# Optimization experiments

Hardware: AMD Instinct MI355X
Metric: run time of the kernel (lower is better)

## Reference

```python
"""Two-layer hybrid decoder trunk (causal), pre-RMSNorm, plain residual adds, final RMSNorm.

Layer 0 (even): one combined input projection feeds two parallel head groups:
  A = forgetting attention (FoX, 8 heads, data-dependent cumulative log-forget bias, swept in 128-query blocks)
  B = retention (RetNet, 8 heads, multi-scale exponential decay, chunkwise-recurrent form, per-head GroupNorm)
  outputs concatenated, multiplied by a SiLU gate path (Mamba-block style), one output projection.
Layer 1 (odd): native sparse attention (NSA, 16 query heads / 4 KV groups) with compressed, selected-block
  (top-k gathered) and sliding-window branches, each with its own K/V projection, sigmoid-gated sum,
  ALiBi distance penalty in all three branches, SiLU gate path, output projection.
Input x: (BATCH, SEQ, D_MODEL) float32. Output: (BATCH, SEQ, D_MODEL).
"""
import jax, jax.numpy as jnp
from jax import lax
import numpy as np

D_MODEL = 1024
BATCH = 4
SEQ = 8192
DEPTH = 2

HEAD_DIM = 64
FOX_HEADS = 8
RET_HEADS = 8
FOX_WIDTH = FOX_HEADS * HEAD_DIM
RET_WIDTH = RET_HEADS * HEAD_DIM
EVEN_MIX_WIDTH = FOX_WIDTH + RET_WIDTH
FOX_Q_BLOCK = 128
RET_CHUNK = 128
EVEN_SIZES = (FOX_WIDTH, FOX_WIDTH, FOX_WIDTH, FOX_HEADS, RET_WIDTH, RET_WIDTH, RET_WIDTH, EVEN_MIX_WIDTH)
EVEN_IN = sum(EVEN_SIZES)
EVEN_SPLITS = tuple(int(v) for v in np.cumsum(EVEN_SIZES)[:-1])
NSA_HEADS = 16
NSA_KV_GROUPS = 4
NSA_HEADS_PER_GROUP = NSA_HEADS // NSA_KV_GROUPS
NSA_WIDTH = NSA_HEADS * HEAD_DIM
NSA_KV_WIDTH = NSA_KV_GROUPS * HEAD_DIM
N_BRANCH = 3
CMP_BLOCK = 32
CMP_STRIDE = 16
CMP_HIDDEN = 256
SLC_BLOCK = 64
SLC_TOPK = 16
WINDOW = 512
NSA_Q_BLOCK = 64
ODD_SIZES = (NSA_WIDTH,) + (NSA_KV_WIDTH,) * 6 + (NSA_HEADS * N_BRANCH, NSA_WIDTH)
ODD_IN = sum(ODD_SIZES)
ODD_SPLITS = tuple(int(v) for v in np.cumsum(ODD_SIZES)[:-1])

RMS_EPS = 1e-6
GN_EPS = 1e-5
NEG = -1e30
FORCE_BONUS = 1e6


def rms_norm(x, g):
    xf = x.astype(jnp.float32)
    y = xf * lax.rsqrt(jnp.mean(xf * xf, axis=-1, keepdims=True) + RMS_EPS)
    return (y * g.astype(jnp.float32)).astype(x.dtype)


def masked_softmax(s, mask):
    s = jnp.where(mask, s, NEG)
    p = jax.nn.softmax(s, axis=-1)
    return jnp.where(mask, p, 0.0)


def alibi_slopes(n):
    return jnp.asarray(2.0 ** (-8.0 * (np.arange(n) + 1) / n), jnp.float32)


def fox_attention(q, k, v, f_logit):
    B, S, H, d = q.shape
    nb = S // FOX_Q_BLOCK
    scale = d ** -0.5
    c = jnp.cumsum(jax.nn.log_sigmoid(f_logit.astype(jnp.float32)), axis=1)
    c_h = c.transpose(0, 2, 1)
    kh = k.transpose(0, 2, 1, 3)
    vh = v.transpose(0, 2, 1, 3)
    qb = q.reshape(B, nb, FOX_Q_BLOCK, H, d).transpose(1, 0, 3, 2, 4)
    cb = c.reshape(B, nb, FOX_Q_BLOCK, H).transpose(1, 0, 3, 2)
    key_pos = jnp.arange(S)

    def block(args):
        qi, ci, bi = args
        t = bi * FOX_Q_BLOCK + jnp.arange(FOX_Q_BLOCK)
        s = jnp.einsum('bhqd,bhkd->bhqk', qi, kh).astype(jnp.float32) * scale
        s = s + ci[..., None] - c_h[:, :, None, :]
        p = masked_softmax(s, key_pos[None, :] <= t[:, None])
        return jnp.einsum('bhqk,bhkd->bhqd', p.astype(vh.dtype), vh)

    o = lax.map(block, (qb, cb, jnp.arange(nb)))
    return o.transpose(1, 0, 3, 2, 4).reshape(B, S, H, d)


def retention_decays(n_heads, chunk):
    lg = np.log(1.0 - 2.0 ** (-5.0 - np.arange(n_heads)))
    i = np.arange(chunk)
    diff = i[:, None] - i[None, :]
    inner = np.where(diff[None] >= 0, np.exp(lg[:, None, None] * np.maximum(diff, 0)[None]), 0.0)
    cross = np.exp(lg[:, None] * (i[None, :] + 1))
    kdec = np.exp(lg[:, None] * (chunk - 1 - i)[None, :])
    cdec = np.exp(lg * chunk)
    return (jnp.asarray(inner, jnp.float32), jnp.asarray(cross, jnp.float32),
            jnp.asarray(kdec, jnp.float32), jnp.asarray(cdec, jnp.float32))


def retention(q, k, v):
    B, S, H, d = q.shape
    n = S // RET_CHUNK
    inner, cross, kdec, cdec = retention_decays(H, RET_CHUNK)

    def chunks(a):
        return a.astype(jnp.float32).reshape(B, n, RET_CHUNK, H, d).transpose(1, 0, 3, 2, 4)

    qc, kc, vc = chunks(q), chunks(k) * (d ** -0.5), chunks(v)

    def step(state, xs):
        qi, ki, vi = xs
        a = jnp.einsum('bhid,bhjd->bhij', qi, ki) * inner
        o = jnp.einsum('bhij,bhje->bhie', a, vi) + jnp.einsum('bhid,bhde->bhie', qi, state) * cross[None, :, :, None]
        state = state * cdec[None, :, None, None] + jnp.einsum('bhjd,bhje->bhde', ki * kdec[None, :, :, None], vi)
        return state, o

    _, o = lax.scan(step, jnp.zeros((B, H, d, d), jnp.float32), (qc, kc, vc))
    o = o.transpose(1, 0, 3, 2, 4).reshape(B, S, H, d)
    mu = jnp.mean(o, axis=-1, keepdims=True)
    var = jnp.mean(jnp.square(o - mu), axis=-1, keepdims=True)
    return ((o - mu) * lax.rsqrt(var + GN_EPS)).reshape(B, S, H * d)


def even_layer(x, norm_g, w_in, b_f, gn_g, w_out):
    B, S, _ = x.shape
    h = rms_norm(x, norm_g)
    u = h @ w_in
    q_f, k_f, v_f, f_l, q_r, k_r, v_r, z = jnp.split(u, EVEN_SPLITS, axis=-1)
    hd = lambda a, n: a.reshape(B, S, n, HEAD_DIM)
    o_f = fox_attention(hd(q_f, FOX_HEADS), hd(k_f, FOX_HEADS), hd(v_f, FOX_HEADS), f_l + b_f)
    o_f = o_f.reshape(B, S, FOX_WIDTH)
    o_r = (retention(hd(q_r, RET_HEADS), hd(k_r, RET_HEADS), hd(v_r, RET_HEADS)) * gn_g).astype(x.dtype)
    y = jnp.concatenate([o_f, o_r], axis=-1) * jax.nn.silu(z)
    return x + y @ w_out


def compress_blocks(a, idx, pe, w1, w2):
    B = a.shape[0]
    nc, l = idx.shape
    ab = a[:, idx] + pe[None, None, :, None, :]
    ab = ab.transpose(0, 1, 3, 2, 4).reshape(B, nc, NSA_KV_GROUPS, l * HEAD_DIM)
    return jax.nn.silu(ab @ w1) @ w2


def nsa_attention(q, kc, vc, ks, vs, kw, vw, gate_logit, pe_k, pe_v, wk1, wk2, wv1, wv2):
    B, S, H, d = q.shape
    G, Hg, QB = NSA_KV_GROUPS, NSA_HEADS_PER_GROUP, NSA_Q_BLOCK
    scale = d ** -0.5
    dtype = q.dtype
    nc = (S - CMP_BLOCK) // CMP_STRIDE + 1
    idx = np.arange(nc)[:, None] * CMP_STRIDE + np.arange(CMP_BLOCK)[None, :]
    cmp_end = jnp.asarray(idx[:, -1], jnp.int32)
    k_cmp = compress_blocks(kc, idx, pe_k, wk1, wk2)
    v_cmp = compress_blocks(vc, idx, pe_v, wv1, wv2)
    ns = S // SLC_BLOCK
    topk = min(SLC_TOPK, ns)
    c0 = np.arange(nc)[:, None] * CMP_STRIDE
    s0 = np.arange(ns)[None, :] * SLC_BLOCK
    overlap = np.clip(np.minimum(c0 + CMP_BLOCK, s0 + SLC_BLOCK) - np.maximum(c0, s0), 0, None)
    cmp_to_slc = jnp.asarray(overlap / CMP_STRIDE, jnp.float32)
    slopes = alibi_slopes(H).reshape(G, Hg)[None, :, :, None, None]
    ks_g = ks.transpose(0, 2, 1, 3)
    vs_g = vs.transpose(0, 2, 1, 3)
    kw_pad = jnp.pad(kw, ((0, 0), (WINDOW, 0), (0, 0), (0, 0)))
    vw_pad = jnp.pad(vw, ((0, 0), (WINDOW, 0), (0, 0), (0, 0)))
    nqb = S // QB
    qb = q.reshape(B, nqb, QB, G, Hg, d).transpose(1, 0, 2, 3, 4, 5)
    gb = gate_logit.reshape(B, nqb, QB, G, Hg, N_BRANCH).transpose(1, 0, 2, 3, 4, 5)
    b_idx = jnp.arange(B)[:, None, None, None]
    g_idx = jnp.arange(G)[None, :, None, None]
    blk = jnp.arange(ns)

    def block(args):
        qi, gi, bi = args
        t = bi * QB + jnp.arange(QB)
        s = jnp.einsum('bqghd,bcgd->bghqc', qi, k_cmp).astype(jnp.float32) * scale
        s = s - slopes * (t[:, None] - cmp_end[None, :]).astype(jnp.float32)
        p_cmp = masked_softmax(s, cmp_end[None, :] <= t[:, None])
        o_cmp = jnp.einsum('bghqc,bcgd->bqghd', p_cmp.astype(dtype), v_cmp)
        imp = p_cmp.sum(axis=2) @ cmp_to_slc
        cur = t // SLC_BLOCK
        valid = blk[None, :] * SLC_BLOCK <= t[:, None]
        forced = (blk[None, :] == 0) | (blk[None, :] == cur[:, None]) | (blk[None, :] == cur[:, None] - 1)
        score = jnp.where(valid, imp + jnp.where(forced, FORCE_BONUS, 0.0), NEG)
        _, sel = lax.top_k(score, topk)
        tok = (sel[..., None] * SLC_BLOCK + jnp.arange(SLC_BLOCK)).reshape(B, G, QB, topk * SLC_BLOCK)
        k_sel = ks_g[b_idx, g_idx, tok]
        v_sel = vs_g[b_idx, g_idx, tok]
        s = jnp.einsum('bqghd,bgqld->bghql', qi, k_sel).astype(jnp.float32) * scale
        s = s - slopes * (t[None, None, :, None] - tok).astype(jnp.float32)[:, :, None]
        p = masked_softmax(s, (tok <= t[None, None, :, None])[:, :, None])
        o_slc = jnp.einsum('bghql,bgqld->bqghd', p.astype(dtype), v_sel)
        start = bi * QB
        k_win = lax.dynamic_slice_in_dim(kw_pad, start, QB + WINDOW, axis=1)
        v_win = lax.dynamic_slice_in_dim(vw_pad, start, QB + WINDOW, axis=1)
        sp = start - WINDOW + jnp.arange(QB + WINDOW)
        wmask = (sp[None, :] <= t[:, None]) & (sp[None, :] > t[:, None] - WINDOW) & (sp[None, :] >= 0)
        s = jnp.einsum('bqghd,bkgd->bghqk', qi, k_win).astype(jnp.float32) * scale
        s = s - slopes * (t[:, None] - sp[None, :]).astype(jnp.float32)
        p = masked_softmax(s, wmask)
        o_win = jnp.einsum('bghqk,bkgd->bqghd', p.astype(dtype), v_win)
        g = jax.nn.sigmoid(gi.astype(jnp.float32)).astype(dtype)
        return g[..., 0:1] * o_cmp + g[..., 1:2] * o_slc + g[..., 2:3] * o_win

    o = lax.map(block, (qb, gb, jnp.arange(nqb)))
    return o.transpose(1, 0, 2, 3, 4, 5).reshape(B, S, H * d)


def odd_layer(x, norm_g, w_in, b_gate, pe_k, pe_v, wk1, wk2, wv1, wv2, w_out):
    B, S, _ = x.shape
    h = rms_norm(x, norm_g)
    u = h @ w_in
    q, kc, vc, ks, vs, kw, vw, gl, z = jnp.split(u, ODD_SPLITS, axis=-1)
    kv = lambda a: a.reshape(B, S, NSA_KV_GROUPS, HEAD_DIM)
    gl = (gl + b_gate).reshape(B, S, NSA_HEADS, N_BRANCH)
    o = nsa_attention(q.reshape(B, S, NSA_HEADS, HEAD_DIM), kv(kc), kv(vc), kv(ks), kv(vs), kv(kw), kv(vw),
                      gl, pe_k, pe_v, wk1, wk2, wv1, wv2)
    return x + (o * jax.nn.silu(z)) @ w_out


def setup_inputs(seed: int = 0) -> dict:
    key = jax.random.key(seed)
    ks = jax.random.split(key, 24)
    ne = (DEPTH + 1) // 2
    no = DEPTH // 2
    nrm = lambda k, shape, sc: jax.random.normal(k, shape, jnp.float32) * sc
    fan_cmp = CMP_BLOCK * HEAD_DIM
    return {
        "x": nrm(ks[0], (BATCH, SEQ, D_MODEL), 1.0),
        "even_norm_g": 1.0 + nrm(ks[1], (ne, D_MODEL), 0.05),
        "even_w_in": nrm(ks[2], (ne, D_MODEL, EVEN_IN), D_MODEL ** -0.5),
        "even_b_f": 1.0 + nrm(ks[3], (ne, FOX_HEADS), 0.1),
        "even_gn_g": 1.0 + nrm(ks[4], (ne, RET_WIDTH), 0.05),
        "even_w_out": nrm(ks[5], (ne, EVEN_MIX_WIDTH, D_MODEL), EVEN_MIX_WIDTH ** -0.5),
        "odd_norm_g": 1.0 + nrm(ks[6], (no, D_MODEL), 0.05),
        "odd_w_in": nrm(ks[7], (no, D_MODEL, ODD_IN), D_MODEL ** -0.5),
        "odd_b_gate": nrm(ks[8], (no, NSA_HEADS * N_BRANCH), 0.1),
        "odd_pe_k": nrm(ks[9], (no, CMP_BLOCK, HEAD_DIM), 0.1),
        "odd_pe_v": nrm(ks[10], (no, CMP_BLOCK, HEAD_DIM), 0.1),
        "odd_wk1": nrm(ks[11], (no, fan_cmp, CMP_HIDDEN), fan_cmp ** -0.5),
        "odd_wk2": nrm(ks[12], (no, CMP_HIDDEN, HEAD_DIM), CMP_HIDDEN ** -0.5),
        "odd_wv1": nrm(ks[13], (no, fan_cmp, CMP_HIDDEN), fan_cmp ** -0.5),
        "odd_wv2": nrm(ks[14], (no, CMP_HIDDEN, HEAD_DIM), CMP_HIDDEN ** -0.5),
        "odd_w_out": nrm(ks[15], (no, NSA_WIDTH, D_MODEL), NSA_WIDTH ** -0.5),
        "final_g": 1.0 + nrm(ks[16], (D_MODEL,), 0.05),
    }


def reference(x, even_norm_g, even_w_in, even_b_f, even_gn_g, even_w_out,
              odd_norm_g, odd_w_in, odd_b_gate, odd_pe_k, odd_pe_v, odd_wk1, odd_wk2, odd_wv1, odd_wv2, odd_w_out,
              final_g):
    for layer in range(DEPTH):
        i = layer // 2
        if layer % 2 == 0:
            x = even_layer(x, even_norm_g[i], even_w_in[i], even_b_f[i], even_gn_g[i], even_w_out[i])
        else:
            x = odd_layer(x, odd_norm_g[i], odd_w_in[i], odd_b_gate[i], odd_pe_k[i], odd_pe_v[i],
                          odd_wk1[i], odd_wk2[i], odd_wv1[i], odd_wv2[i], odd_w_out[i])
    return rms_norm(x, final_g)
```

## Files before the change

kernel.hip:

```cpp
#include <hip/hip_runtime.h>
#include <hip/hip_cooperative_groups.h>
#include <stdint.h>
#include <stdio.h>
namespace cg = cooperative_groups;

typedef unsigned short u16;
typedef short bf16x8 __attribute__((ext_vector_type(8)));
typedef short bf16x4 __attribute__((ext_vector_type(4)));
typedef float f32x4 __attribute__((ext_vector_type(4)));

#ifndef ONE_LAUNCH
#define ONE_LAUNCH 1
#endif

#define MTOK 32768
#define SEQ 8192
#define DM 1024
#define LDQ 3072
#define LOG2E 1.4426950408889634f
#define TS 72
#define IMPS 132
#define LDS_BYTES 147520
#define NTHR 512
#define NWAVE 8
#define NPHASE 13

#define MiB (1024ull * 1024ull)
#define WS_HBF   (0ull)
#define WS_DS    (0ull)
#define WS_ST    (32ull * MiB)
#define WS_QK    (64ull * MiB)
#define WS_VT    (256ull * MiB)
#define WS_Y     (352ull * MiB)
#define WS_WT0   (416ull * MiB)
#define WS_WT1   (WS_WT0 + 4352ull * 1024 * 2)
#define WS_WO0   (WS_WT1 + 3840ull * 1024 * 2)
#define WS_WO1   (WS_WO0 + 1024ull * 1024 * 2)
#define WS_W1K   (WS_WO1 + 1024ull * 1024 * 2)
#define WS_W1V   (WS_W1K + 256ull * 2048 * 2)
#define WS_W2K   (WS_W1V + 256ull * 2048 * 2)
#define WS_W2V   (WS_W2K + 256ull * 256 * 2)
#define WS_FLOG  (440ull * MiB)
#define WS_CFOX  (441ull * MiB)
#define WS_GL    (442ull * MiB)
#define WS_HC    (448ull * MiB)
#define WS_KCMP  (456ull * MiB)
#define WS_VCMPT (457ull * MiB)
#define WS_PEP   (458ull * MiB)
#define WS_PEB   (WS_PEP + 65536ull)
#define WS_KMAX  (WS_PEB + 4096ull)
#define WS_SSQ   (459ull * MiB)
#define WS_BAR   (460ull * MiB)

struct Params {
  const float *x, *e_ng, *e_win, *e_bf, *e_gn, *e_wout;
  const float *o_ng, *o_win, *o_bg, *o_pek, *o_pev, *o_wk1, *o_wk2, *o_wv1, *o_wv2, *o_wout, *fin_g;
  float* out;
  unsigned char* ws;
  int ph_lo, ph_hi, coop, pad;
};

typedef __bf16 bf16v2 __attribute__((ext_vector_type(2)));
typedef float f32v2 __attribute__((ext_vector_type(2)));
__device__ __forceinline__ uint32_t pack2(float a, float b) {
  f32v2 v = {a, b};
  bf16v2 r = __builtin_convertvector(v, bf16v2);
  return *(uint32_t*)&r;
}
__device__ __forceinline__ u16 f2bf(float f) { return (u16)(pack2(f, 0.f) & 0xffffu); }
__device__ __forceinline__ float bf2f(u16 h) { return __uint_as_float(((uint32_t)h) << 16); }
__device__ __forceinline__ float ex2(float x) { return __builtin_amdgcn_exp2f(x); }
__device__ __forceinline__ float silu_f(float z) { return z * __builtin_amdgcn_rcpf(1.f + ex2(-z * LOG2E)); }
__device__ __forceinline__ float sigmoid_f(float z) { return __builtin_amdgcn_rcpf(1.f + ex2(-z * LOG2E)); }

__device__ __forceinline__ int opq(int v) { asm volatile("" : "+v"(v)); return v; }
__device__ __forceinline__ int opqs(int v) { asm volatile("" : "+s"(v)); return v; }
#define TIDX opq(p.pad * 64 + (int)__lane_id())
#define BIDX opqs((int)blockIdx.x)
template <int N> __device__ __forceinline__ int dpp_ror_i(int v) { return __builtin_amdgcn_mov_dpp(v, 0x120 + N, 0xf, 0xf, false); }
template <int N> __device__ __forceinline__ float dpp_ror_f(float v) { return __builtin_bit_cast(float, __builtin_amdgcn_mov_dpp(__builtin_bit_cast(int, v), 0x120 + N, 0xf, 0xf, false)); }
__device__ __forceinline__ int dpp_xor1_i(int v) { return __builtin_amdgcn_mov_dpp(v, 0xB1, 0xf, 0xf, false); }
__device__ __forceinline__ int dpp_xor2_i(int v) { return __builtin_amdgcn_mov_dpp(v, 0x4E, 0xf, 0xf, false); }
#define MFMA(a, b, c) __builtin_amdgcn_mfma_f32_16x16x32_bf16((a), (b), (c), 0, 0, 0)

__device__ __forceinline__ void rms_rows(const Params& p, const float* __restrict__ x, const float* __restrict__ g, u16* __restrict__ h) {
  const int lane = TIDX & 63, wave = TIDX >> 6;
  for (int row = BIDX * NWAVE + wave; row < MTOK; row += gridDim.x * NWAVE) {
    const float4* xr = (const float4*)(x + (size_t)row * DM);
    float4 v[4];
    float ss = 0.f;
#pragma unroll
    for (int i = 0; i < 4; ++i) {
      v[i] = xr[lane + 64 * i];
      ss += v[i].x * v[i].x + v[i].y * v[i].y + v[i].z * v[i].z + v[i].w * v[i].w;
    }
#pragma unroll
    for (int o = 32; o >= 1; o >>= 1) ss += __shfl_xor(ss, o);
    const float rstd = rsqrtf(ss * (1.f / DM) + 1e-6f);
#pragma unroll
    for (int i = 0; i < 4; ++i) {
      float4 gg = ((const float4*)g)[lane + 64 * i];
      uint2 o;
      o.x = pack2(v[i].x * rstd * gg.x, v[i].y * rstd * gg.y);
      o.y = pack2(v[i].z * rstd * gg.z, v[i].w * rstd * gg.w);
      *(uint2*)(h + (size_t)row * DM + (lane + 64 * i) * 4) = o;
    }
  }
}

__device__ __forceinline__ void rms_rows_fl(const Params& p, float* ldsf) {
  const float* __restrict__ x = p.x; const float* __restrict__ g = p.e_ng;
  u16* __restrict__ h = (u16*)(p.ws + WS_HBF);
  float* __restrict__ fl = (float*)(p.ws + WS_FLOG);
  const int tid = TIDX, lane = tid & 63, wave = tid >> 6;
  for (int i = tid; i < 8 * DM; i += NTHR) { const int j = i >> 10, k = i & 1023; ldsf[i] = g[k] * p.e_win[(size_t)k * 4104 + 1536 + j]; }
  __syncthreads();
  for (int row = BIDX * NWAVE + wave; row < MTOK; row += gridDim.x * NWAVE) {
    const float4* xr = (const float4*)(x + (size_t)row * DM);
    float4 v[4];
    float ss = 0.f;
#pragma unroll
    for (int i = 0; i < 4; ++i) {
      v[i] = xr[lane + 64 * i];
      ss += v[i].x * v[i].x + v[i].y * v[i].y + v[i].z * v[i].z + v[i].w * v[i].w;
    }
#pragma unroll
    for (int o = 32; o >= 1; o >>= 1) ss += __shfl_xor(ss, o);
    const float rstd = rsqrtf(ss * (1.f / DM) + 1e-6f);
#pragma unroll
    for (int i = 0; i < 4; ++i) {
      float4 gg = ((const float4*)g)[lane + 64 * i];
      uint2 o;
      o.x = pack2(v[i].x * rstd * gg.x, v[i].y * rstd * gg.y);
      o.y = pack2(v[i].z * rstd * gg.z, v[i].w * rstd * gg.w);
      *(uint2*)(h + (size_t)row * DM + (lane + 64 * i) * 4) = o;
    }
    float myf = 0.f;
#pragma unroll
    for (int j = 0; j < 8; ++j) {
      float d = 0.f;
#pragma unroll
      for (int i = 0; i < 4; ++i) {
        const float4 w4 = *(const float4*)(ldsf + j * DM + (lane + 64 * i) * 4);
        d += v[i].x * w4.x + v[i].y * w4.y + v[i].z * w4.z + v[i].w * w4.w;
      }
#pragma unroll
      for (int o = 32; o >= 1; o >>= 1) d += __shfl_xor(d, o);
      if (lane == j) myf = d * rstd;
    }
    if (lane < 8) fl[(size_t)row * 8 + lane] = myf;
  }
}

__device__ __forceinline__ int map_col(int MAP, int n) {
  if (MAP == 0) {
    if (n < 1024) return n;
    if (n < 2048) return n + 520;
    if (n < 3072) return n + 1032;
    if (n < 3584) return n - 2048;
    if (n < 4096) return n - 1016;
    if (n < 4104) return n - 2560;
    return -1;
  } else if (MAP == 1) {
    if (n < 1792) return n;
    if (n < 2048) return n + 256;
    if (n < 3072) return n + 560;
    if (n < 3328) return n - 1280;
    if (n < 3584) return n - 1024;
    if (n < 3632) return n - 1024;
    return -1;
  } else if (MAP == 2) {
    return n;
  }
  return n;
}

__device__ __forceinline__ void conv_t(const Params& p, u16* __restrict__ dst, const float* __restrict__ src, int K, int nsrc, int ndst, int MAP) {
  const int total = ndst * (K >> 3);
  for (int id = BIDX * NTHR + TIDX; id < total; id += gridDim.x * NTHR) {
    const int n = id % ndst, kc = id / ndst;
    const int sc = map_col(MAP, n);
    const bool okc = (sc >= 0 && sc < nsrc);
    const int scc = okc ? sc : 0;
    float v[8];
#pragma unroll
    for (int i = 0; i < 8; ++i) v[i] = src[(size_t)(kc * 8 + i) * nsrc + scc];
#pragma unroll
    for (int i = 0; i < 8; ++i) v[i] = okc ? v[i] : 0.f;
    uint4 o;
    o.x = pack2(v[0], v[1]); o.y = pack2(v[2], v[3]); o.z = pack2(v[4], v[5]); o.w = pack2(v[6], v[7]);
    *(uint4*)(dst + (size_t)n * K + kc * 8) = o;
  }
}

__device__ __forceinline__ void pe_partial(const Params& p) {
  float* part = (float*)(p.ws + WS_PEP);
  for (int task = BIDX; task < 32; task += gridDim.x) {
    const int kv = task >> 4, kc = task & 15, n = TIDX;
    if (n >= 256) continue;
    const float* pe = kv ? p.o_pev : p.o_pek;
    const float* w1 = kv ? p.o_wv1 : p.o_wk1;
    float acc = 0.f;
#pragma unroll 16
    for (int k = kc * 128; k < kc * 128 + 128; ++k) acc += pe[k] * w1[(size_t)k * 256 + n];
    part[(kv * 16 + kc) * 256 + n] = acc;
  }
}

#define GST (512 * TS)
template <bool swapped>
__device__ __forceinline__ void gemm_compute(const u16* cur, f32x4 (&acc)[8][4], int wpa, int wpb, int l16, int gk) {
  const u16* sA = cur + (wpa * 128 + l16) * TS + gk * 8;
  const u16* sB = cur + (256 + wpb * 64 + l16) * TS + gk * 8;
#pragma unroll 1
  for (int kk = 0; kk < 2; ++kk) {
    bf16x8 fa[8], fb[4];
#pragma unroll
    for (int i = 0; i < 8; ++i) fa[i] = *(const bf16x8*)(sA + i * 16 * TS + kk * 32);
#pragma unroll
    for (int j = 0; j < 4; ++j) fb[j] = *(const bf16x8*)(sB + j * 16 * TS + kk * 32);
    if (swapped) {
#pragma unroll
      for (int i = 0; i < 8; ++i)
#pragma unroll
        for (int j = 0; j < 4; ++j) acc[i][j] = MFMA(fb[j], fa[i], acc[i][j]);
    } else {
#pragma unroll
      for (int i = 0; i < 8; ++i)
#pragma unroll
        for (int j = 0; j < 4; ++j) acc[i][j] = MFMA(fa[i], fb[j], acc[i][j]);
    }
  }
}
template <bool swapped>
__device__ __forceinline__ void gemm_mainloop(const Params& p, const u16* __restrict__ Ab, const uint32_t (&pa)[4], const u16* __restrict__ Bb,
                                              const uint32_t (&pb)[4], int a_kstride, int nk,
                                              u16* lds, f32x4 (&acc)[8][4],
                                              bool primed = false, const u16* __restrict__ Abn = nullptr, const u16* __restrict__ Bbn = nullptr) {
  const int tid = TIDX, lane = tid & 63, wave = tid >> 6;
  const int l16 = lane & 15, gk = lane >> 4;
  const int wpa = wave >> 2, wpb = wave & 3;
  const int woff = (tid >> 3) * TS + (tid & 7) * 8;
  uint4 ra0, ra1, ra2, ra3, rb0, rb1, rb2, rb3;
#define G_LD(kidx) { const u16* Ap_ = Ab + (size_t)(kidx) * a_kstride; const u16* Bp_ = Bb + (size_t)(kidx) * 64;   \
    ra0 = *(const uint4*)(Ap_ + pa[0]); ra1 = *(const uint4*)(Ap_ + pa[1]); ra2 = *(const uint4*)(Ap_ + pa[2]); ra3 = *(const uint4*)(Ap_ + pa[3]); \
    rb0 = *(const uint4*)(Bp_ + pb[0]); rb1 = *(const uint4*)(Bp_ + pb[1]); rb2 = *(const uint4*)(Bp_ + pb[2]); rb3 = *(const uint4*)(Bp_ + pb[3]); }
#define G_ST(D) { u16* D_ = (D) + woff;                                                                               \
    *(uint4*)(D_) = ra0; *(uint4*)(D_ + 64 * TS) = ra1; *(uint4*)(D_ + 128 * TS) = ra2; *(uint4*)(D_ + 192 * TS) = ra3;  \
    *(uint4*)(D_ + 256 * TS) = rb0; *(uint4*)(D_ + 320 * TS) = rb1; *(uint4*)(D_ + 384 * TS) = rb2; *(uint4*)(D_ + 448 * TS) = rb3; }
  if (!primed) {
    G_LD(0)
    __syncthreads();
    G_ST(lds)
    __syncthreads();
  }
#pragma unroll
  for (int i = 0; i < 8; ++i)
#pragma unroll
    for (int j = 0; j < 4; ++j) acc[i][j] = (f32x4){0.f, 0.f, 0.f, 0.f};
#pragma unroll 1
  for (int ks = 0; ks < nk; ++ks) {
    const bool last = (ks + 1 == nk);
    const bool more = !last || (Abn != nullptr);
    if (more) {
      if (!last) G_LD(ks + 1)
      else { const u16* Ab = Abn; const u16* Bb = Bbn; G_LD(0) }
    }
    gemm_compute<swapped>(lds + (ks & 1) * GST, acc, wpa, wpb, l16, gk);
    if (more) G_ST(lds + ((ks + 1) & 1) * GST)
    __syncthreads();
  }
#undef G_LD
#undef G_ST
}
#define GEMM_OFFS(rowstrideA, rowstrideB)                                   \
  uint32_t pa[4], pb[4];                                                    \
  _Pragma("unroll") for (int i = 0; i < 4; ++i) {                           \
    pa[i] = (uint32_t)((tid >> 3) + 64 * i) * (rowstrideA) + (tid & 7) * 8; \
    pb[i] = (uint32_t)((tid >> 3) + 64 * i) * (rowstrideB) + (tid & 7) * 8; \
  }

__device__ __forceinline__ void gemm_inproj(const Params& p, int layer, u16* lds, int part) {
  const u16* A = (const u16*)(p.ws + WS_HBF);
  const u16* Bt = (const u16*)(p.ws + (layer ? WS_WT1 : WS_WT0));
  u16* QK = (u16*)(p.ws + WS_QK);
  u16* VT = (u16*)(p.ws + WS_VT);
  float* F = (float*)(p.ws + (layer ? WS_GL : WS_FLOG));
  const int NT = layer ? 14 : 16;
  const int seg_trans_end = layer ? 28 : 32;
  const int nvalidF = layer ? 48 : 8, ldf = layer ? 48 : 8;
  const int tid = TIDX, lane = tid & 63, wave = tid >> 6, l16 = lane & 15, gk = lane >> 4;
  const int wpa = wave >> 2, wpb = wave & 3;
  const int bid = BIDX;
  int xcd = bid & 7, nloc = (int)gridDim.x >> 3, lrank = bid >> 3;
  { const uint4 cw = *(const uint4*)((const unsigned char*)lds + 147456);
    const int c0 = __builtin_amdgcn_readfirstlane((int)cw.x), c1 = __builtin_amdgcn_readfirstlane((int)cw.y);
    const int c2 = __builtin_amdgcn_readfirstlane((int)cw.z), c3 = __builtin_amdgcn_readfirstlane((int)cw.w);
    if (c1 == 8 && c0 * 8 == (int)gridDim.x) { xcd = c3; lrank = c2; } }
  const int qbeg = part ? bid - 64 : lrank, qend = part ? (bid >= 64 ? 128 : -(1 << 20)) : 16 * NT, qstep = part ? (int)gridDim.x - 64 : nloc;
  bool primed = false;
  for (int q = qbeg; q < qend; q += qstep) {
    const int mt = part ? q : xcd * 16 + q / NT, nt = part ? NT : q % NT;
    const int m0 = mt * 256, n0 = nt * 256;
    const int qn = q + qstep;
    const bool has_next = (part == 0) && (qn < qend);
    const u16* Abn = has_next ? A + (size_t)((xcd * 16 + qn / NT) * 256) * DM : nullptr;
    const u16* Bbn = has_next ? Bt + (size_t)((qn % NT) * 256) * DM : nullptr;
    const int mw = m0 + wpa * 128, nw = n0 + wpb * 64;
    const int seg = nw >> 7;
    int mode;
    if (seg < 24) mode = (layer == 0 && seg >= 12 && seg < 16) ? 2 : 0;
    else if (seg < seg_trans_end) mode = 1;
    else if (seg == seg_trans_end) mode = 3;
    else mode = 4;
    const int seg0 = nt * 2;
    const bool swapped = !((seg0 >= 24 && seg0 < seg_trans_end) || (layer == 0 && seg0 >= 12 && seg0 < 16));
    GEMM_OFFS(DM, DM)
    f32x4 acc[8][4];
    if (swapped) gemm_mainloop<true>(p, A + (size_t)m0 * DM, pa, Bt + (size_t)n0 * DM, pb, 64, 16, lds, acc, primed, Abn, Bbn);
    else gemm_mainloop<false>(p, A + (size_t)m0 * DM, pa, Bt + (size_t)n0 * DM, pb, 64, 16, lds, acc, primed, Abn, Bbn);
    primed = has_next;
    const float* ssq_g = (const float*)(p.ws + WS_SSQ);
    const bool tile_normal = (nt < 12) && !(layer == 0 && nt >= 6 && nt < 8);
    if (tile_normal) {
      u16* stg = lds + GST;
      const int ES = 264;
#pragma unroll 1
      for (int half = 0; half < 2; ++half) {
        __syncthreads();
        if (wpa == half) {
#pragma unroll
          for (int i = 0; i < 8; ++i) {
            const float rs = layer ? rsqrtf(ssq_g[mw + i * 16 + l16] * (1.f / DM) + 1e-6f) : 1.f;
#pragma unroll
            for (int j = 0; j < 4; ++j) {
              uint2 o; o.x = pack2(acc[i][j][0] * rs, acc[i][j][1] * rs); o.y = pack2(acc[i][j][2] * rs, acc[i][j][3] * rs);
              *(uint2*)(stg + (i * 16 + l16) * ES + wpb * 64 + j * 16 + gk * 4) = o;
            }
          }
        }
        __syncthreads();
#pragma unroll
        for (int c = 0; c < 8; ++c) {
          const int idx = tid + NTHR * c, row = idx >> 5, ch = idx & 31;
          const uint4 v = *(const uint4*)(stg + row * ES + ch * 8);
          *(uint4*)(QK + (size_t)(m0 + half * 128 + row) * LDQ + n0 + ch * 8) = v;
        }
      }
      __syncthreads();
    } else if (mode == 0 || mode == 3) {
#pragma unroll
      for (int i = 0; i < 8; ++i) {
        const int m = mw + i * 16 + l16;
        const float rs = layer ? rsqrtf(ssq_g[m] * (1.f / DM) + 1e-6f) : 1.f;
#pragma unroll
        for (int j = 0; j < 4; ++j) {
          const int n = nw + j * 16 + gk * 4;
          const float a0 = acc[i][j][0] * rs, a1 = acc[i][j][1] * rs, a2 = acc[i][j][2] * rs, a3 = acc[i][j][3] * rs;
          if (mode == 0) {
            uint2 o; o.x = pack2(a0, a1); o.y = pack2(a2, a3);
            *(uint2*)(QK + (size_t)m * LDQ + n) = o;
          } else {
            const int nn = n - seg * 128;
            if (nn < nvalidF) *(float4*)(F + (size_t)m * ldf + nn) = (float4){a0, a1, a2, a3};
          }
        }
      }
    } else if (mode == 1 || mode == 2) {
#pragma unroll
      for (int i = 0; i < 8; ++i) {
        const int m = mw + i * 16 + gk * 4;
        float rs0 = 1.f, rs1 = 1.f, rs2 = 1.f, rs3 = 1.f;
        if (layer) {
          const float4 q4 = *(const float4*)(ssq_g + m);
          rs0 = rsqrtf(q4.x * (1.f / DM) + 1e-6f); rs1 = rsqrtf(q4.y * (1.f / DM) + 1e-6f);
          rs2 = rsqrtf(q4.z * (1.f / DM) + 1e-6f); rs3 = rsqrtf(q4.w * (1.f / DM) + 1e-6f);
        }
#pragma unroll
        for (int j = 0; j < 4; ++j) {
          const int n = nw + j * 16 + l16;
          const float a0 = acc[i][j][0] * rs0, a1 = acc[i][j][1] * rs1, a2 = acc[i][j][2] * rs2, a3 = acc[i][j][3] * rs3;
          if (mode == 1) {
            const int trow = n - 3072;
            uint2 o; o.x = pack2(a0, a1); o.y = pack2(a2, a3);
            *(uint2*)(VT + (size_t)trow * MTOK + m) = o;
          } else {
            const int trow = n - 512;
            const int h = (nw - 1536) >> 6;
            const float lg2 = log1pf(-exp2f(-5.f - (float)h)) * LOG2E;
            const float lane_dec = 0.125f * ex2(lg2 * (float)(127 - gk * 4));
            QK[(size_t)(m + 0) * LDQ + n] = f2bf(a0); QK[(size_t)(m + 1) * LDQ + n] = f2bf(a1);
            QK[(size_t)(m + 2) * LDQ + n] = f2bf(a2); QK[(size_t)(m + 3) * LDQ + n] = f2bf(a3);
            const float s0 = a0 * lane_dec * ex2(lg2 * (float)(-(i * 16 + 0))), s1 = a1 * lane_dec * ex2(lg2 * (float)(-(i * 16 + 1)));
            const float s2 = a2 * lane_dec * ex2(lg2 * (float)(-(i * 16 + 2))), s3 = a3 * lane_dec * ex2(lg2 * (float)(-(i * 16 + 3)));
            uint2 o; o.x = pack2(s0, s1); o.y = pack2(s2, s3);
            *(uint2*)(VT + (size_t)trow * MTOK + m) = o;
          }
        }
      }
    }
  }
}

__device__ __forceinline__ void gemm_outproj(const Params& p, int layer, u16* lds) {
  const u16* A = (const u16*)(p.ws + WS_Y);
  const u16* Bt = (const u16*)(p.ws + (layer ? WS_WO1 : WS_WO0));
  const float* res = layer ? p.out : p.x;
  float* out = p.out;
  u16* hb_out = (u16*)(p.ws + WS_HBF);
  float* ssq_g = (float*)(p.ws + WS_SSQ);
  const int tid = TIDX, lane = tid & 63, wave = tid >> 6, l16 = lane & 15, gk = lane >> 4;
  const int wpa = wave >> 2, wpb = wave & 3;
  const int bid = BIDX;
  int xcd = bid & 7, nloc = (int)gridDim.x >> 3, lrank = bid >> 3;
  { const uint4 cw = *(const uint4*)((const unsigned char*)lds + 147456);
    const int c0 = __builtin_amdgcn_readfirstlane((int)cw.x), c1 = __builtin_amdgcn_readfirstlane((int)cw.y);
    const int c2 = __builtin_amdgcn_readfirstlane((int)cw.z), c3 = __builtin_amdgcn_readfirstlane((int)cw.w);
    if (c1 == 8 && c0 * 8 == (int)gridDim.x) { xcd = c3; lrank = c2; } }
  bool primed = false;
  for (int q = lrank; q < 16 * 4; q += nloc) {
    const int mt = xcd * 16 + (q >> 2), nt = q & 3;
    const int m0 = mt * 256, n0 = nt * 256;
    const int qn = q + nloc;
    const bool has_next = qn < 16 * 4;
    const u16* Abn = has_next ? A + (size_t)((xcd * 16 + (qn >> 2)) * 256) * DM : nullptr;
    const u16* Bbn = has_next ? Bt + (size_t)((qn & 3) * 256) * DM : nullptr;
    GEMM_OFFS(DM, DM)
    f32x4 acc[8][4];
    gemm_mainloop<true>(p, A + (size_t)m0 * DM, pa, Bt + (size_t)n0 * DM, pb, 64, 16, lds, acc, primed, Abn, Bbn);
    primed = has_next;
    const int tid2 = TIDX, lane2 = tid2 & 63, wave2 = tid2 >> 6, l16b = lane2 & 15, gkb = lane2 >> 4;
    const int mw = m0 + (wave2 >> 2) * 128, nw = n0 + (wave2 & 3) * 64;
#pragma unroll
    for (int i = 0; i < 8; ++i) {
      const int m = mw + i * 16 + l16b;
      float sq = 0.f;
#pragma unroll
      for (int j = 0; j < 4; ++j) {
        const int n = nw + j * 16 + gkb * 4;
        const float4 r = *(const float4*)(res + (size_t)m * DM + n);
        const float4 v = (float4){r.x + acc[i][j][0], r.y + acc[i][j][1], r.z + acc[i][j][2], r.w + acc[i][j][3]};
        *(float4*)(out + (size_t)m * DM + n) = v;
        if (layer == 0) {
          const float4 gg = *(const float4*)(p.o_ng + n);
          uint2 hb; hb.x = pack2(v.x * gg.x, v.y * gg.y); hb.y = pack2(v.z * gg.z, v.w * gg.w);
          *(uint2*)(hb_out + (size_t)m * DM + n) = hb;
          sq += v.x * v.x + v.y * v.y + v.z * v.z + v.w * v.w;
        }
      }
      if (layer == 0) {
        sq += __shfl_xor(sq, 16); sq += __shfl_xor(sq, 32);
        if (gkb == 0) atomicAdd(ssq_g + m, sq);
      }
    }
  }
}

__device__ __forceinline__ void gemm_cmp2_tile(const Params& p, u16* lds, int kv, int mt) {
  const int tid = TIDX, lane = tid & 63, wave = tid >> 6, l16 = lane & 15, gk = lane >> 4;
  const int wpa = wave >> 2, wpb = wave & 3;
  {
    const int m0 = mt * 256;
    const u16* A = (const u16*)(p.ws + WS_HC) + (size_t)kv * 8192 * 256;
    const u16* Bt = (const u16*)(p.ws + (kv ? WS_W2V : WS_W2K));
    GEMM_OFFS(256, 256)
    f32x4 acc[8][4];
    const bool swapped = (kv == 0);
    if (swapped) gemm_mainloop<true>(p, A + (size_t)m0 * 256, pa, Bt, pb, 64, 4, lds, acc);
    else gemm_mainloop<false>(p, A + (size_t)m0 * 256, pa, Bt, pb, 64, 4, lds, acc);
    const int mw = m0 + wpa * 128, nw = wpb * 64;
    if (swapped) {
      u16* kc_ = (u16*)(p.ws + WS_KCMP);
#pragma unroll
      for (int i = 0; i < 8; ++i)
#pragma unroll
        for (int j = 0; j < 4; ++j) {
          const int n = nw + j * 16 + gk * 4;
          const int m = mw + i * 16 + l16;
          if (n < 64) {
            uint2 o; o.x = pack2(acc[i][j][0], acc[i][j][1]); o.y = pack2(acc[i][j][2], acc[i][j][3]);
            *(uint2*)(kc_ + (size_t)m * 64 + n) = o;
          }
        }
      if (wpb == 0) {
        float mxn = 0.f;
#pragma unroll
        for (int i = 0; i < 8; ++i) {
          float ss = 0.f;
#pragma unroll
          for (int j = 0; j < 4; ++j) ss += acc[i][j][0] * acc[i][j][0] + acc[i][j][1] * acc[i][j][1] + acc[i][j][2] * acc[i][j][2] + acc[i][j][3] * acc[i][j][3];
          ss += __shfl_xor(ss, 16); ss += __shfl_xor(ss, 32);
          mxn = fmaxf(mxn, ss);
        }
#pragma unroll
        for (int o2 = 1; o2 <= 8; o2 <<= 1) mxn = fmaxf(mxn, __shfl_xor(mxn, o2));
        if (lane == 0) atomicMax((uint32_t*)(p.ws + WS_KMAX) + 16 + ((mw >> 9) & 3), __float_as_uint(mxn));
      }
    } else {
      u16* vt = (u16*)(p.ws + WS_VCMPT);
#pragma unroll
      for (int i = 0; i < 8; ++i)
#pragma unroll
        for (int j = 0; j < 4; ++j) {
          const int m = mw + i * 16 + gk * 4;
          const int n = nw + j * 16 + l16;
          if (n < 64) {
            uint2 o; o.x = pack2(acc[i][j][0], acc[i][j][1]); o.y = pack2(acc[i][j][2], acc[i][j][3]);
            *(uint2*)(vt + (size_t)(m >> 9) * 32768 + (size_t)n * 512 + (m & 511)) = o;
          }
        }
    }
  }
}

__device__ __forceinline__ void gemm_cmp1(const Params& p, u16* lds) {
  const u16* U = (const u16*)(p.ws + WS_QK);
  const float* peb = (const float*)(p.ws + WS_PEB);
  const int tid = TIDX, lane = tid & 63, wave = tid >> 6, l16 = lane & 15, gk = lane >> 4;
  const int wpa = wave >> 2, wpb = wave & 3;
  for (int tile = BIDX; tile < 64; tile += gridDim.x) {
    const int kv = tile >> 5, mt = tile & 31;
    const int m0 = mt * 256;
    const u16* Bt = (const u16*)(p.ws + (kv ? WS_W1V : WS_W1K));
    u16* Hc = (u16*)(p.ws + WS_HC) + (size_t)kv * 8192 * 256;
    uint32_t pa[4], pb[4];
#pragma unroll
    for (int i = 0; i < 4; ++i) {
      const int row = (tid >> 3) + 64 * i, kc = tid & 7;
      const int r = m0 + row, bg = r >> 9, cc = r & 511, b = bg >> 2, g = bg & 3;
      int tok0 = cc * 16; if (tok0 > SEQ - 32) tok0 = SEQ - 32;
      pa[i] = (uint32_t)(b * SEQ + tok0) * LDQ + 1024 + kv * 256 + g * 64 + kc * 8;
      pb[i] = (uint32_t)row * 2048 + kc * 8;
    }
    f32x4 acc[8][4];
    gemm_mainloop<true>(p, U, pa, Bt, pb, LDQ, 32, lds, acc);
    const int tid2 = TIDX, lane2 = tid2 & 63, wave2 = tid2 >> 6;
    const int mw = m0 + (wave2 >> 2) * 128, nw = (wave2 & 3) * 64;
#pragma unroll
    for (int i = 0; i < 8; ++i)
#pragma unroll
      for (int j = 0; j < 4; ++j) {
        const int n = nw + j * 16 + (lane2 >> 4) * 4;
        const int m = mw + i * 16 + (lane2 & 15);
        const float4 bb = *(const float4*)(peb + kv * 256 + n);
        float v0 = silu_f(acc[i][j][0] + bb.x), v1 = silu_f(acc[i][j][1] + bb.y);
        float v2 = silu_f(acc[i][j][2] + bb.z), v3 = silu_f(acc[i][j][3] + bb.w);
        if ((m & 511) == 511) { v0 = v1 = v2 = v3 = 0.f; }
        uint2 o; o.x = pack2(v0, v1); o.y = pack2(v2, v3);
        *(uint2*)(Hc + (size_t)m * 256 + n) = o;
      }
    __threadfence_block();
    __syncthreads();
    gemm_cmp2_tile(p, lds, kv, mt);
  }
}

#define TILE_LD(R, src, stride) { R##0 = *(const uint4*)((src) + (long)(tid >> 3) * (stride) + (tid & 7) * 8); }
#define TILE_ST(dst, R) { *(uint4*)((dst) + (tid >> 3) * TS + (tid & 7) * 8) = R##0; }
#define VPOS(c) ((((c) >> 2) * 32) + ((2 * ((c) & 1)) * 8) + ((((c) & 3) >> 1) * 4))
#define TILE_STV_(dst, val) { const int c_ = tid & 7; u16* d_ = (dst) + (tid >> 3) * TS + VPOS(c_); \
    *(uint2*)(d_) = make_uint2((val).x, (val).y); *(uint2*)(d_ + 8) = make_uint2((val).z, (val).w); }
#define TILE_STV(dst, R) TILE_STV_(dst, R##0)
__device__ __forceinline__ void qk_tile(const u16* sK, const bf16x8 (&q)[2], f32x4 (&s)[4], int l16, int gk) {
#pragma unroll
  for (int kt = 0; kt < 4; ++kt) s[kt] = (f32x4){0.f, 0.f, 0.f, 0.f};
#pragma unroll
  for (int ks = 0; ks < 2; ++ks)
#pragma unroll
    for (int kt = 0; kt < 4; ++kt) {
      bf16x8 kf = *(const bf16x8*)(sK + (kt * 16 + l16) * TS + ks * 32 + gk * 8);
      s[kt] = MFMA(kf, q[ks], s[kt]);
    }
}
__device__ __forceinline__ void pv_tile(const u16* sV, const float (&pp)[4][4], f32x4 (&o)[4], int l16, int gk) {
  bf16x8 pf[2];
#pragma unroll
  for (int ks2 = 0; ks2 < 2; ++ks2) {
    uint4 t;
    t.x = pack2(pp[2 * ks2][0], pp[2 * ks2][1]); t.y = pack2(pp[2 * ks2][2], pp[2 * ks2][3]);
    t.z = pack2(pp[2 * ks2 + 1][0], pp[2 * ks2 + 1][1]); t.w = pack2(pp[2 * ks2 + 1][2], pp[2 * ks2 + 1][3]);
    pf[ks2] = *(bf16x8*)&t;
  }
#pragma unroll
  for (int dt = 0; dt < 4; ++dt)
#pragma unroll
    for (int ks2 = 0; ks2 < 2; ++ks2) {
      const bf16x8 vf = *(const bf16x8*)(sV + (dt * 16 + l16) * TS + ks2 * 32 + gk * 8);
      o[dt] = MFMA(vf, pf[ks2], o[dt]);
    }
}

__device__ __forceinline__ void fox_phase(const Params& p, u16* lds) {
  const u16* QK = (const u16*)(p.ws + WS_QK);
  const u16* VT = (const u16*)(p.ws + WS_VT);
  const float* cf = (const float*)(p.ws + WS_CFOX);
  u16* Y = (u16*)(p.ws + WS_Y);
  const int tid = TIDX, lane = tid & 63, w = tid >> 6, l16 = lane & 15, gk = lane >> 4;
  const float scale2 = 0.125f * LOG2E;
  for (int unit = BIDX; unit < 2048; unit += gridDim.x) {
    const int bh = unit & 31, qblk = 63 - (unit >> 5), b = bh >> 3, h = bh & 7;
    const int tq0 = qblk * 128 + w * 16;
    const int t = tq0 + l16;
    const float* cfr = cf + (size_t)bh * SEQ;
    bf16x8 q[2];
#pragma unroll
    for (int ks = 0; ks < 2; ++ks) q[ks] = *(const bf16x8*)(QK + (size_t)(b * SEQ + t) * LDQ + h * 64 + ks * 32 + gk * 8);
    const float cq2 = cfr[t] * LOG2E;
    f32x4 o[4];
    float m = -1e30f, l = 0.f;
#pragma unroll
    for (int dt = 0; dt < 4; ++dt) o[dt] = (f32x4){0.f, 0.f, 0.f, 0.f};
    const int ntiles = qblk * 2 + 2;
    const int iw = qblk * 2 + (w >> 2);
    const u16* ksrc = QK + (size_t)(b * SEQ) * LDQ + 512 + h * 64;
    const u16* vsrc = VT + (size_t)(h * 64) * MTOK + (size_t)b * SEQ;
    float qs = 0.f;
#pragma unroll
    for (int ks = 0; ks < 2; ++ks)
#pragma unroll
      for (int e = 0; e < 8; ++e) { const float v = bf2f((u16)q[ks][e]); qs += v * v; }
    qs += __shfl_xor(qs, 16); qs += __shfl_xor(qs, 32);
#pragma unroll
    for (int o2 = 1; o2 <= 8; o2 <<= 1) qs = fmaxf(qs, __shfl_xor(qs, o2));
    float* red = (float*)(lds + 256 * TS);
    if (lane == 0) red[w] = qs;
    __syncthreads();
    float qmax2 = red[0];
#pragma unroll
    for (int i = 1; i < NWAVE; ++i) qmax2 = fmaxf(qmax2, red[i]);
    const float kmax2 = __uint_as_float(((const uint32_t*)(p.ws + WS_KMAX))[h]);
    const float T2 = 2.f * scale2 * sqrtf(qmax2 * kmax2) * 1.001f + 48.f;
    const float cfirst2 = cfr[qblk * 128] * LOG2E;
    int i_lo = 0;
    for (int base = qblk * 2 - 1; base >= 0; base -= 64) {
      const int ti = base - lane;
      bool skip = false;
      if (ti >= 0) skip = (cfirst2 - cfr[ti * 64 + 63] * LOG2E) < -T2;
      const unsigned long long bal = __ballot(skip);
      if (bal) { i_lo = base - (int)__builtin_ctzll(bal) + 1; break; }
    }
    uint4 rk0, rv0;
    TILE_LD(rk, ksrc + (size_t)i_lo * 64 * LDQ, LDQ); TILE_LD(rv, vsrc + i_lo * 64, MTOK);
    TILE_ST(lds + (i_lo & 1) * (128 * TS), rk); TILE_STV(lds + (i_lo & 1) * (128 * TS) + 64 * TS, rv);
    __syncthreads();
    for (int i = i_lo; i < ntiles; ++i) {
      u16* cur = lds + (i & 1) * (128 * TS);
      const bool more = (i + 1 < ntiles);
      if (more) { TILE_LD(rk, ksrc + (size_t)(i + 1) * 64 * LDQ, LDQ); TILE_LD(rv, vsrc + (i + 1) * 64, MTOK); }
      if (i <= iw) {
        const int s0 = i * 64;
        const bool diag = (i == iw);
        f32x4 s[4];
        qk_tile(cur, q, s, l16, gk);
        float xv[4][4];
        float mx = -1e30f;
#pragma unroll
        for (int kt = 0; kt < 4; ++kt) {
          const float4 c4 = *(const float4*)(cfr + s0 + kt * 16 + gk * 4);
          const float ck[4] = {c4.x, c4.y, c4.z, c4.w};
#pragma unroll
          for (int r = 0; r < 4; ++r) {
            float v = fmaf(s[kt][r], scale2, cq2 - ck[r] * LOG2E);
            if (diag && (s0 + kt * 16 + gk * 4 + r > t)) v = -1e30f;
            xv[kt][r] = v; mx = fmaxf(mx, v);
          }
        }
        mx = fmaxf(mx, __shfl_xor(mx, 16)); mx = fmaxf(mx, __shfl_xor(mx, 32));
        const float mnew = fmaxf(m, mx);
        const float alpha = ex2(m - mnew);
        m = mnew;
        const float muse = fmaxf(mnew, -1e20f);
        float rs = 0.f;
#pragma unroll
        for (int kt = 0; kt < 4; ++kt)
#pragma unroll
          for (int r = 0; r < 4; ++r) { xv[kt][r] = ex2(xv[kt][r] - muse); rs += xv[kt][r]; }
        l = l * alpha + rs;
#pragma unroll
        for (int dt = 0; dt < 4; ++dt) o[dt] *= alpha;
        pv_tile(cur + 64 * TS, xv, o, l16, gk);
      }
      if (more) { u16* nxt = lds + ((i + 1) & 1) * (128 * TS); TILE_ST(nxt, rk); TILE_STV(nxt + 64 * TS, rv); }
      __syncthreads();
    }
    {
      float lt = l; lt += __shfl_xor(lt, 16); lt += __shfl_xor(lt, 32);
      const float inv = lt > 0.f ? 1.f / lt : 0.f;
      const size_t mrow = (size_t)(b * SEQ + t);
#pragma unroll
      for (int dt = 0; dt < 4; ++dt) {
        const int col = h * 64 + dt * 16 + gk * 4;
        const uint2 zz = *(const uint2*)(QK + mrow * LDQ + 2048 + col);
        const float z0 = bf2f(zz.x & 0xffff), z1 = bf2f(zz.x >> 16), z2 = bf2f(zz.y & 0xffff), z3 = bf2f(zz.y >> 16);
        uint2 ov;
        ov.x = pack2(o[dt][0] * inv * silu_f(z0), o[dt][1] * inv * silu_f(z1));
        ov.y = pack2(o[dt][2] * inv * silu_f(z2), o[dt][3] * inv * silu_f(z3));
        *(uint2*)(Y + mrow * DM + col) = ov;
      }
    }
  }
}

__device__ __forceinline__ void fox_knorm(const Params& p) {
  const u16* QK = (const u16*)(p.ws + WS_QK);
  uint32_t* km = (uint32_t*)(p.ws + WS_KMAX);
  const int tid = TIDX, lane = tid & 63, wave = tid >> 6;
  float mx = 0.f;
  for (int row = BIDX * NWAVE + wave; row < MTOK; row += gridDim.x * NWAVE) {
    const uint4 v = *(const uint4*)(QK + (size_t)row * LDQ + 512 + lane * 8);
    const float a0 = bf2f(v.x & 0xffff), a1 = bf2f(v.x >> 16), a2 = bf2f(v.y & 0xffff), a3 = bf2f(v.y >> 16);
    const float a4 = bf2f(v.z & 0xffff), a5 = bf2f(v.z >> 16), a6 = bf2f(v.w & 0xffff), a7 = bf2f(v.w >> 16);
    float ss = a0 * a0 + a1 * a1 + a2 * a2 + a3 * a3 + a4 * a4 + a5 * a5 + a6 * a6 + a7 * a7;
    ss += __shfl_xor(ss, 1); ss += __shfl_xor(ss, 2); ss += __shfl_xor(ss, 4);
    mx = fmaxf(mx, ss);
  }
  if ((lane & 7) == 0) atomicMax(&km[lane >> 3], __float_as_uint(mx));
}

__device__ __forceinline__ void fox_scan(const Params& p, float* ldsf) {
  const float* fl = (const float*)(p.ws + WS_FLOG);
  float* cf = (float*)(p.ws + WS_CFOX);
  double* sd = (double*)ldsf;
  const int tid = TIDX;
  for (int bh = BIDX; bh < 32; bh += gridDim.x) {
    const int b = bh >> 3, h = bh & 7;
    const float bf = p.e_bf[h];
    float ls[16];
    double sum = 0.0;
#pragma unroll
    for (int i = 0; i < 16; ++i) {
      const float xx = fl[(size_t)(b * SEQ + tid * 16 + i) * 8 + h] + bf;
      ls[i] = fminf(xx, 0.f) - log1pf(__expf(-fabsf(xx)));
      sum += (double)ls[i];
    }
    __syncthreads();
    sd[tid] = sum;
    __syncthreads();
    double pre = 0.0;
    for (int j = 0; j < tid; ++j) pre += sd[j];
#pragma unroll
    for (int i = 0; i < 16; ++i) { pre += (double)ls[i]; cf[(size_t)bh * SEQ + tid * 16 + i] = (float)pre; }
  }
}

__device__ __forceinline__ void ret_stepA(const Params& p) {
  const u16* VT = (const u16*)(p.ws + WS_VT);
  float* dS = (float*)(p.ws + WS_DS);
  const int tid_ = TIDX, lane = tid_ & 63, w8 = tid_ >> 6, w = w8 & 3, l16 = lane & 15, gk = lane >> 4;
  for (int u2 = BIDX; u2 < 1024; u2 += gridDim.x) {
    const int u = u2 * 2 + (w8 >> 2);
    const int bh = u >> 6, n = u & 63, b = bh >> 3, h = bh & 7;
    const size_t mcol = (size_t)b * SEQ + n * 128;
    f32x4 acc[4];
#pragma unroll
    for (int dt = 0; dt < 4; ++dt) acc[dt] = (f32x4){0.f, 0.f, 0.f, 0.f};
#pragma unroll
    for (int ks = 0; ks < 4; ++ks) {
      bf16x8 af = *(const bf16x8*)(VT + (size_t)(512 + h * 64 + w * 16 + l16) * MTOK + mcol + ks * 32 + gk * 8);
#pragma unroll
      for (int dt = 0; dt < 4; ++dt) {
        bf16x8 bfr = *(const bf16x8*)(VT + (size_t)(1024 + h * 64 + dt * 16 + l16) * MTOK + mcol + ks * 32 + gk * 8);
        acc[dt] = MFMA(af, bfr, acc[dt]);
      }
    }
#pragma unroll
    for (int dt = 0; dt < 4; ++dt)
#pragma unroll
      for (int r = 0; r < 4; ++r) dS[(size_t)u * 4096 + (w * 16 + gk * 4 + r) * 64 + dt * 16 + l16] = acc[dt][r];
  }
}
__device__ __forceinline__ void ret_stepB(const Params& p) {
  const float* dS = (const float*)(p.ws + WS_DS);
  u16* st = (u16*)(p.ws + WS_ST);
  for (int idx = BIDX * NTHR + TIDX; idx < 32 * 4096; idx += gridDim.x * NTHR) {
    const int bh = idx >> 12, ed = idx & 4095, h = bh & 7;
    const float cdec = __expf(log1pf(-exp2f(-5.f - (float)h)) * 128.f);
    float s = 0.f;
#pragma unroll 1
    for (int n0 = 0; n0 < 64; n0 += 16) {
      float d[16];
#pragma unroll
      for (int k = 0; k < 16; ++k) d[k] = dS[(size_t)(bh * 64 + n0 + k) * 4096 + ed];
#pragma unroll
      for (int k = 0; k < 16; ++k) {
        st[(size_t)(bh * 64 + n0 + k) * 4096 + ed] = f2bf(s);
        s = s * cdec + d[k];
      }
    }
  }
}
__device__ __forceinline__ void ret_stepC(const Params& p, u16* lds) {
  const u16* QK = (const u16*)(p.ws + WS_QK);
  const u16* VT = (const u16*)(p.ws + WS_VT);
  const u16* st = (const u16*)(p.ws + WS_ST);
  u16* Y = (u16*)(p.ws + WS_Y);
  const int tid = TIDX, lane = tid & 63, w = tid >> 6, l16 = lane & 15, gk = lane >> 4;
  for (int u = BIDX; u < 2048; u += gridDim.x) {
    const int bh = u >> 6, n = u & 63, b = bh >> 3, h = bh & 7;
    const size_t m0 = (size_t)b * SEQ + n * 128;
    const float lg2 = log1pf(-exp2f(-5.f - (float)h)) * LOG2E;
    __syncthreads();
    {
      uint4 r0;
      TILE_LD(r, QK + m0 * LDQ + 1536 + h * 64, LDQ); TILE_ST(lds, r);
      TILE_LD(r, VT + (size_t)(512 + h * 64) * MTOK + m0, MTOK); TILE_STV(lds + 64 * TS, r);
      TILE_LD(r, QK + (m0 + 64) * LDQ + 1536 + h * 64, LDQ); TILE_ST(lds + 128 * TS, r);
      TILE_LD(r, VT + (size_t)(512 + h * 64) * MTOK + m0 + 64, MTOK); TILE_STV(lds + 192 * TS, r);
      TILE_LD(r, st + (size_t)u * 4096, 64); TILE_ST(lds + 256 * TS, r);
    }
    __syncthreads();
    const int iq = 16 * w + l16;
    const size_t mrow = m0 + iq;
    bf16x8 q[2];
#pragma unroll
    for (int ks = 0; ks < 2; ++ks) q[ks] = *(const bf16x8*)(QK + mrow * LDQ + 1024 + h * 64 + ks * 32 + gk * 8);
    f32x4 o[4];
#pragma unroll
    for (int dt = 0; dt < 4; ++dt) o[dt] = (f32x4){0.f, 0.f, 0.f, 0.f};
#pragma unroll
    for (int dt = 0; dt < 4; ++dt)
#pragma unroll
      for (int ks = 0; ks < 2; ++ks) {
        bf16x8 sf = *(const bf16x8*)(lds + 256 * TS + (dt * 16 + l16) * TS + ks * 32 + gk * 8);
        o[dt] = MFMA(sf, q[ks], o[dt]);
      }
    const float cross = ex2(lg2 * (float)(iq + 1));
#pragma unroll
    for (int dt = 0; dt < 4; ++dt) o[dt] *= cross;
#pragma unroll
    for (int k64 = 0; k64 < 2; ++k64) {
      if (k64 * 64 <= 16 * w + 15) {
        f32x4 s[4];
        qk_tile(lds + k64 * 128 * TS, q, s, l16, gk);
        float pp[4][4];
#pragma unroll
        for (int kt = 0; kt < 4; ++kt)
#pragma unroll
          for (int r = 0; r < 4; ++r) {
            const int j = k64 * 64 + kt * 16 + gk * 4 + r;
            pp[kt][r] = (j <= iq) ? s[kt][r] * 0.125f * ex2(lg2 * (float)(iq - j)) : 0.f;
          }
        pv_tile(lds + k64 * 128 * TS + 64 * TS, pp, o, l16, gk);
      }
    }
    float sm = 0.f;
#pragma unroll
    for (int dt = 0; dt < 4; ++dt) sm += o[dt][0] + o[dt][1] + o[dt][2] + o[dt][3];
    sm += __shfl_xor(sm, 16); sm += __shfl_xor(sm, 32);
    const float mu = sm * (1.f / 64.f);
    float vs = 0.f;
#pragma unroll
    for (int dt = 0; dt < 4; ++dt)
#pragma unroll
      for (int r = 0; r < 4; ++r) { const float d = o[dt][r] - mu; vs += d * d; }
    vs += __shfl_xor(vs, 16); vs += __shfl_xor(vs, 32);
    const float rstd = rsqrtf(vs * (1.f / 64.f) + 1e-5f);
#pragma unroll
    for (int dt = 0; dt < 4; ++dt) {
      const int col = h * 64 + dt * 16 + gk * 4;
      const float4 gg = *(const float4*)(p.e_gn + col);
      const uint2 zz = *(const uint2*)(QK + mrow * LDQ + 2048 + 512 + col);
      const float z0 = bf2f(zz.x & 0xffff), z1 = bf2f(zz.x >> 16), z2 = bf2f(zz.y & 0xffff), z3 = bf2f(zz.y >> 16);
      uint2 ov;
      ov.x = pack2((o[dt][0] - mu) * rstd * gg.x * silu_f(z0), (o[dt][1] - mu) * rstd * gg.y * silu_f(z1));
      ov.y = pack2((o[dt][2] - mu) * rstd * gg.z * silu_f(z2), (o[dt][3] - mu) * rstd * gg.w * silu_f(z3));
      *(uint2*)(Y + mrow * DM + 512 + col) = ov;
    }
  }
}

__device__ __forceinline__ void nsa_tile_interior(const u16* sK, const u16* sV, const bf16x8 (&q)[2], f32x4 (&acc)[4],
                                                  float& m, float& l, float slope2, const float (&sk)[16],
                                                  int t, int pos0, bool lanesel, int lane, bool fixm) {
  const int l16 = lane & 15, gk = lane >> 4;
  const float scale2 = 0.125f * LOG2E;
  f32x4 s[4];
  qk_tile(sK, q, s, l16, gk);
  const float c0 = fmaf(-slope2, (float)(t - pos0 - gk * 4), lanesel ? 0.f : -1e30f);
  float xv[4][4];
  float mx = -1e30f;
#pragma unroll
  for (int kt = 0; kt < 4; ++kt)
#pragma unroll
    for (int r = 0; r < 4; ++r) { xv[kt][r] = fmaf(s[kt][r], scale2, sk[kt * 4 + r]); mx = fmaxf(mx, xv[kt][r]); }
  if (fixm) {
    const float offf = c0 - m;
    float rsf = 0.f;
#pragma unroll
    for (int kt = 0; kt < 4; ++kt)
#pragma unroll
      for (int r = 0; r < 4; ++r) { xv[kt][r] = ex2(xv[kt][r] + offf); rsf += xv[kt][r]; }
    l += rsf;
    pv_tile(sV, xv, acc, l16, gk);
    return;
  }
  mx += c0;
  mx = fmaxf(mx, __shfl_xor(mx, 16)); mx = fmaxf(mx, __shfl_xor(mx, 32));
  const float mnew = fmaxf(m, mx);
  const float alpha = ex2(m - mnew);
  m = mnew;
  const float off = c0 - fmaxf(mnew, -1e20f);
  float rs = 0.f;
#pragma unroll
  for (int kt = 0; kt < 4; ++kt)
#pragma unroll
    for (int r = 0; r < 4; ++r) { xv[kt][r] = ex2(xv[kt][r] + off); rs += xv[kt][r]; }
  l = l * alpha + rs;
  if (__any(alpha != 1.f)) {
#pragma unroll
    for (int dt = 0; dt < 4; ++dt) acc[dt] *= alpha;
  }
  pv_tile(sV, xv, acc, l16, gk);
}
template <int BR>
__device__ __forceinline__ void nsa_tile(const u16* sK, const u16* sV, const bf16x8 (&q)[2], f32x4 (&acc)[4],
                                         float& m, float& l, float slope2, float gmul,
                                         int t, int pos0, int pstride, int wl, bool lanesel,
                                         float* imp_row, int jbase, float& carry, int lane, float* imp_scale = nullptr, bool fixm = false) {
  const int l16 = lane & 15, gk = lane >> 4;
  const float scale2 = 0.125f * LOG2E;
  const unsigned wle = lanesel ? (unsigned)wl : 0u;
  f32x4 s[4];
  qk_tile(sK, q, s, l16, gk);
  float xv[4][4];
  float mx = -1e30f;
#pragma unroll
  for (int kt = 0; kt < 4; ++kt)
#pragma unroll
    for (int r = 0; r < 4; ++r) {
      const int dist = t - (pos0 + (kt * 16 + gk * 4 + r) * pstride);
      const float pen = ((unsigned)dist < wle) ? 0.f : -1e30f;
      const float v = fmaf(s[kt][r], scale2, fmaf(-slope2, (float)dist, pen));
      xv[kt][r] = v; mx = fmaxf(mx, v);
    }
  if (BR == 2 && fixm) {
    float rsf = 0.f;
#pragma unroll
    for (int kt = 0; kt < 4; ++kt)
#pragma unroll
      for (int r = 0; r < 4; ++r) { xv[kt][r] = ex2(xv[kt][r] - m); rsf += xv[kt][r]; }
    l += rsf;
    pv_tile(sV, xv, acc, l16, gk);
    return;
  }
  if (BR != 1) {
    mx = fmaxf(mx, __shfl_xor(mx, 16)); mx = fmaxf(mx, __shfl_xor(mx, 32));
    const float mnew = fmaxf(m, mx);
    const float alpha = ex2(m - mnew);
    m = mnew;
    const float muse = fmaxf(mnew, -1e20f);
    float rs = 0.f;
#pragma unroll
    for (int kt = 0; kt < 4; ++kt)
#pragma unroll
      for (int r = 0; r < 4; ++r) { xv[kt][r] = ex2(xv[kt][r] - muse); rs += xv[kt][r]; }
    l = l * alpha + rs;
    if (BR == 2 || BR == 3) {
#pragma unroll
      for (int dt = 0; dt < 4; ++dt) acc[dt] *= alpha;
    }
    if (BR == 3) {
      float p3[4];
#pragma unroll
      for (int kt = 0; kt < 4; ++kt) {
        p3[kt] = xv[kt][3];
        imp_row[jbase + kt * 4 + gk] = 2.f * (xv[kt][0] + xv[kt][1] + xv[kt][2]) + xv[kt][3];
      }
      const int srcl = (lane + 48) & 63;
      const float carry_s = carry * alpha;
#pragma unroll
      for (int kt = 0; kt < 4; ++kt) {
        const float same = __shfl(p3[kt], srcl);
        const float prev = __shfl(kt > 0 ? p3[kt > 0 ? kt - 1 : 0] : carry_s, srcl);
        imp_row[jbase + kt * 4 + gk] += (gk == 0) ? prev : same;
      }
      carry = p3[3];
      if (gk == 0) *imp_scale = mnew;
    }
    if (BR == 2 || BR == 3) pv_tile(sV, xv, acc, l16, gk);
  } else {
    const float muse = fmaxf(m, -1e20f);
    float p3[4];
#pragma unroll
    for (int kt = 0; kt < 4; ++kt) {
      float pn[4];
#pragma unroll
      for (int r = 0; r < 4; ++r) { pn[r] = ex2(xv[kt][r] - muse) * l; xv[kt][r] = pn[r] * gmul; }
      p3[kt] = pn[3];
      xv[kt][0] = xv[kt][0];
      imp_row[jbase + kt * 4 + gk] = 2.f * (pn[0] + pn[1] + pn[2]) + pn[3];
    }
    const int srcl = (lane + 48) & 63;
#pragma unroll
    for (int kt = 0; kt < 4; ++kt) {
      const float same = __shfl(p3[kt], srcl);
      const float prev = __shfl(kt > 0 ? p3[kt > 0 ? kt - 1 : 0] : carry, srcl);
      imp_row[jbase + kt * 4 + gk] += (gk == 0) ? prev : same;
    }
    carry = p3[3];
    pv_tile(sV, xv, acc, l16, gk);
  }
}

__device__ __forceinline__ void nsa_phase(const Params& p, u16* lds) {
  const u16* U = (const u16*)(p.ws + WS_QK);
  const u16* VT = (const u16*)(p.ws + WS_VT);
  const u16* KC = (const u16*)(p.ws + WS_KCMP);
  const u16* VC = (const u16*)(p.ws + WS_VCMPT);
  const float* GL = (const float*)(p.ws + WS_GL);
  u16* Y = (u16*)(p.ws + WS_Y);
  float* imp = (float*)(lds + 512 * TS);
  uint32_t* umask = (uint32_t*)(imp + 128 * IMPS);
  int* ulist = (int*)(umask + 4);
  const int tid = TIDX, lane = tid & 63, w = tid >> 6, l16 = lane & 15, gk = lane >> 4;
  const int qt = w & 1, hd = w >> 1;
  uint2* totl = (uint2*)imp + 128 + (size_t)w * 256 + lane;
  const int BIG = 1 << 30;
  int* uslot = ulist + 128;
  unsigned* uctr = (unsigned*)(p.ws + WS_KMAX) + 24;
  for (;;) {
    __syncthreads();
    if (tid == 0) uslot[0] = (int)atomicAdd(uctr, 1u);
    __syncthreads();
    const int unit = uslot[0];
    if (unit >= 4096) break;
    const int bg = unit & 15, qh = 255 - (unit >> 4), b = bg >> 2, g = bg & 3;
    const int t0 = qh * 32, qb = t0 >> 6, t = t0 + 16 * qt + l16;
    const size_t mrow = (size_t)b * SEQ + t;
    const int h = g * 4 + hd;
    bf16x8 q[2];
#pragma unroll
    for (int ks = 0; ks < 2; ++ks) q[ks] = *(const bf16x8*)(U + mrow * LDQ + h * 64 + ks * 32 + gk * 8);
    const float slope2 = exp2f(-0.5f * (float)(h + 1)) * LOG2E;
    const float g1 = sigmoid_f(GL[mrow * 48 + h * 3] + p.o_bg[h * 3]);
    float sk[16];
#pragma unroll
    for (int i = 0; i < 16; ++i) sk[i] = slope2 * (float)((i >> 2) * 16 + (i & 3));
    float qn2 = 0.f;
#pragma unroll
    for (int ks = 0; ks < 2; ++ks)
#pragma unroll
      for (int e = 0; e < 8; ++e) { const float v = bf2f((u16)q[ks][e]); qn2 += v * v; }
    qn2 += __shfl_xor(qn2, 16); qn2 += __shfl_xor(qn2, 32);
#pragma unroll
    for (int o2 = 1; o2 <= 8; o2 <<= 1) qn2 = fmaxf(qn2, __shfl_xor(qn2, o2));
    const uint32_t* kmx = (const uint32_t*)(p.ws + WS_KMAX);
    const float sc2 = 0.125f * LOG2E;
    const float T_slc = 2.02f * sc2 * sqrtf(qn2 * __uint_as_float(kmx[8 + g])) + 48.f;
    const float T_win = 2.02f * sc2 * sqrtf(qn2 * __uint_as_float(kmx[12 + g])) + 48.f;
    const float T_cmp = 2.05f * sc2 * sqrtf(qn2 * __uint_as_float(kmx[16 + g])) + 16.f * slope2 + 48.f;
    const int tq0w = t0 + 16 * qt;
    const float mfix_slc = 1.01f * sc2 * sqrtf(qn2 * __uint_as_float(kmx[8 + g])), mfix_win = 1.01f * sc2 * sqrtf(qn2 * __uint_as_float(kmx[12 + g]));
    f32x4 acc[4];
    float m = -1e30f, l = 0.f;
#pragma unroll
    for (int dt = 0; dt < 4; ++dt) acc[dt] = (f32x4){0.f, 0.f, 0.f, 0.f};
    __syncthreads();
    for (int i = tid; i < 128 * IMPS; i += NTHR) imp[i] = 0.f;
    if (tid < 4) umask[tid] = 0u;
    float* imp_row = imp + (hd * 32 + 16 * qt + l16) * IMPS;
    float carry = 0.f;
    uint4 rk0, rk1, rk2, rk3, rv0, rv1, rv2, rv3;
    u16* impbase_unused = nullptr; (void)impbase_unused;
#define SLOT(k) (lds + (k) * (128 * TS))
#define LD1(k, kp, ks_, vp, vs_) { rk##k = *(const uint4*)((kp) + (long)(tid >> 3) * (ks_) + (tid & 7) * 8); rv##k = *(const uint4*)((vp) + (long)(tid >> 3) * (vs_) + (tid & 7) * 8); }
#define ST1(k) { *(uint4*)(SLOT(k) + (tid >> 3) * TS + (tid & 7) * 8) = rk##k; TILE_STV_(SLOT(k) + 64 * TS, rv##k) }
    const int ntc = ((t0 >> 4) >> 6) + 1;
    const u16* kcs = KC + (size_t)bg * 512 * 64;
    const u16* vcs = VC + (size_t)bg * 32768;
#define CMP_LD(k, i) if ((i) < ntc) LD1(k, kcs + (size_t)(i) * 64 * 64, 64, vcs + (i) * 64, 512)
    float* mrec = (float*)(uslot + 4) + (w * 16 + l16) * 8;
    {
      const int ngrp = (ntc + 3) >> 2;
      CMP_LD(0, 0) CMP_LD(1, 1) CMP_LD(2, 2) CMP_LD(3, 3)
#pragma unroll 1
      for (int gi = 0; gi < ngrp; ++gi) {
        const int ib = gi * 4;
        __syncthreads();
        if (ib < ntc) ST1(0) if (ib + 1 < ntc) ST1(1) if (ib + 2 < ntc) ST1(2) if (ib + 3 < ntc) ST1(3)
        __syncthreads();
        if (gi + 1 < ngrp) { CMP_LD(0, ib + 4) CMP_LD(1, ib + 5) CMP_LD(2, ib + 6) CMP_LD(3, ib + 7) }
#pragma unroll 1
        for (int k = 0; k < 4; ++k) {
          const int i = ib + k;
          if (i < ntc) {
            const int dmin = tq0w - (16 * (64 * i + 63) + 31);
            if (dmin > 0 && slope2 * (float)dmin > T_cmp) { carry = 0.f; if (gk == 0) mrec[i] = -1e30f; continue; }
            nsa_tile<3>(SLOT(k), SLOT(k) + 64 * TS, q, acc, m, l, slope2, g1, t, 16 * (64 * i) + 31, 16, BIG, true, imp_row, 16 * i, carry, lane, mrec + i);
          }
        }
      }
      float lt = l; lt += __shfl_xor(lt, 16); lt += __shfl_xor(lt, 32);
      const float inv = lt > 0.f ? 1.f / lt : 0.f;
      const float mfin = fmaxf(m, -1e20f);
#pragma unroll 1
      for (int i = 0; i < ntc; ++i) {
        const float f = ex2(fmaxf(mrec[i], -1e20f) - mfin) * inv;
#pragma unroll
        for (int kt = 0; kt < 4; ++kt) imp_row[16 * i + kt * 4 + gk] *= f;
      }
      const float og = g1 * inv;
#pragma unroll
      for (int dt = 0; dt < 4; ++dt) acc[dt] *= og;
    }
    __syncthreads();
    {
      const int qi = w * 4 + gk;
      const int c8 = l16 * 8;
      uint32_t selb = 0u;
      if (qb < 16) {
#pragma unroll
        for (int i = 0; i < 8; ++i) if (c8 + i <= qb) selb |= (1u << i);
      } else {
        float val[8];
        const float* ra = imp + qi * IMPS + c8;
#pragma unroll
        for (int i4 = 0; i4 < 2; ++i4) {
          const float4 v0 = *(const float4*)(ra + 4 * i4);
          const float4 v1 = *(const float4*)(ra + 32 * IMPS + 4 * i4);
          const float4 v2 = *(const float4*)(ra + 64 * IMPS + 4 * i4);
          const float4 v3 = *(const float4*)(ra + 96 * IMPS + 4 * i4);
          val[4 * i4] = ((v0.x + v1.x) + v2.x) + v3.x; val[4 * i4 + 1] = ((v0.y + v1.y) + v2.y) + v3.y;
          val[4 * i4 + 2] = ((v0.z + v1.z) + v2.z) + v3.z; val[4 * i4 + 3] = ((v0.w + v1.w) + v2.w) + v3.w;
        }
#pragma unroll
        for (int i = 0; i < 8; ++i) {
          const int j = c8 + i;
          const bool forced = (j == 0) || (j == qb) || (j == qb - 1);
          if (forced) selb |= (1u << i);
          if (forced || j > qb) val[i] = -1.f;
        }
#pragma unroll 1
        for (int it = 0; it < 13; ++it) {
          float best = -2.f; int bj = 0;
#pragma unroll
          for (int i = 0; i < 8; ++i) {
            const float v = ((selb >> i) & 1u) ? -1.f : val[i];
            if (v > best) { best = v; bj = c8 + i; }
          }
#define TOPK_STEP(N) { const float ov = dpp_ror_f<N>(best); const int oj = dpp_ror_i<N>(bj); if (ov > best || (ov == best && oj < bj)) { best = ov; bj = oj; } }
          TOPK_STEP(1) TOPK_STEP(2) TOPK_STEP(4) TOPK_STEP(8)
#undef TOPK_STEP
          if ((bj >> 3) == l16) selb |= (1u << (bj & 7));
        }
      }
      uint32_t wd = selb << ((l16 & 3) * 8);
      wd |= (uint32_t)dpp_xor1_i((int)wd); wd |= (uint32_t)dpp_xor2_i((int)wd);
      __syncthreads();
      uint32_t* selw = (uint32_t*)imp;
      if ((l16 & 3) == 0) selw[qi * 4 + (l16 >> 2)] = wd;
      uint32_t uq = wd; uq |= __shfl_xor(uq, 16); uq |= __shfl_xor(uq, 32);
      if (gk == 0 && (l16 & 3) == 0) atomicOr(&umask[l16 >> 2], uq);
    }
    __syncthreads();
    const uint32_t* selq = (const uint32_t*)imp + (16 * qt + l16) * 4;
    const uint32_t sel0 = selq[0], sel1 = selq[1], sel2 = selq[2], sel3 = selq[3];
    uint32_t wun0 = sel0, wun1 = sel1, wun2 = sel2, wun3 = sel3;
#define OR_ROW(N) { wun0 |= (uint32_t)dpp_ror_i<N>((int)wun0); wun1 |= (uint32_t)dpp_ror_i<N>((int)wun1); wun2 |= (uint32_t)dpp_ror_i<N>((int)wun2); wun3 |= (uint32_t)dpp_ror_i<N>((int)wun3); }
    OR_ROW(1) OR_ROW(2) OR_ROW(4) OR_ROW(8)
#undef OR_ROW
    int nsl = 0;
    {
      const uint32_t u0 = umask[0], u1 = umask[1], u2 = umask[2], u3 = umask[3];
      nsl = __popc(u0) + __popc(u1) + __popc(u2) + __popc(u3);
      if (tid < 128) {
        const uint32_t uw = tid < 32 ? u0 : tid < 64 ? u1 : tid < 96 ? u2 : u3;
        if ((uw >> (tid & 31)) & 1u) {
          int pos = __popc(uw & ((1u << (tid & 31)) - 1u));
          if (tid >= 32) pos += __popc(u0);
          if (tid >= 64) pos += __popc(u1);
          if (tid >= 96) pos += __popc(u2);
          ulist[pos] = tid;
        }
      }
    }
    __syncthreads();
#pragma unroll
    for (int dt = 0; dt < 4; ++dt) {
      uint2 o2; o2.x = pack2(acc[dt][0], acc[dt][1]); o2.y = pack2(acc[dt][2], acc[dt][3]);
      totl[dt * 64] = o2;
    }
#pragma unroll 1
    for (int br = 1; br < 3; ++br) {
      const float mfix = (br == 1) ? mfix_slc : mfix_win;
      const bool fixm = mfix < 50.f;
      m = fixm ? mfix : -1e30f; l = 0.f;
#pragma unroll
      for (int dt = 0; dt < 4; ++dt) acc[dt] = (f32x4){0.f, 0.f, 0.f, 0.f};
      int wfirst = ((t0 - 511) >> 6) << 6; if (wfirst < 0) wfirst = 0;
      const int nt = (br == 1) ? nsl : ((qb * 64 - wfirst) >> 6) + 1;
      const int ngrp = (nt + 3) >> 2;
      const u16* kb = U + (size_t)b * SEQ * LDQ + (br == 1 ? 1536 : 1792) + g * 64;
      const u16* vb = VT + (size_t)((br == 1 ? 0 : 256) + g * 64) * MTOK + (size_t)b * SEQ;
#define SRC_S0(i) ((br == 1) ? ulist[nt - 1 - (i)] * 64 : wfirst + 64 * (nt - 1 - (i)))
#define BR_LD(k, i) if ((i) < nt) { const int s_ = SRC_S0(i); LD1(k, kb + (size_t)s_ * LDQ, LDQ, vb + s_, MTOK) }
      BR_LD(0, 0) BR_LD(1, 1) BR_LD(2, 2) BR_LD(3, 3)
#pragma unroll 1
      for (int gi = 0; gi < ngrp; ++gi) {
        const int ib = gi * 4;
        __syncthreads();
        if (ib < nt) ST1(0) if (ib + 1 < nt) ST1(1) if (ib + 2 < nt) ST1(2) if (ib + 3 < nt) ST1(3)
        __syncthreads();
        if (gi + 1 < ngrp) { BR_LD(0, ib + 4) BR_LD(1, ib + 5) BR_LD(2, ib + 6) BR_LD(3, ib + 7) }
#pragma unroll 1
        for (int k = 0; k < 4; ++k) {
          const int i = ib + k;
          if (i < nt) {
            const int s0 = SRC_S0(i);
            bool wsel = true, ls = true;
            int wl = 512;
            if (br == 1) {
              const int j = s0 >> 6, jw = j >> 5, jb = j & 31;
              const uint32_t ww = jw == 0 ? wun0 : jw == 1 ? wun1 : jw == 2 ? wun2 : wun3;
              const uint32_t sw = jw == 0 ? sel0 : jw == 1 ? sel1 : jw == 2 ? sel2 : sel3;
              wsel = (ww >> jb) & 1u; ls = (sw >> jb) & 1u; wl = BIG;
            }
            if (wsel) {
              const int dminw = tq0w - (s0 + 63);
              if (dminw > 0 && slope2 * (float)dminw > (br == 1 ? T_slc : T_win)) wsel = false;
            }
            if (wsel) {
              const int tq0 = t0 + 16 * qt;
              const bool interior = (s0 + 63 <= tq0) && (br == 1 || s0 + 512 > tq0 + 15);
              if (interior) nsa_tile_interior(SLOT(k), SLOT(k) + 64 * TS, q, acc, m, l, slope2, sk, t, s0, ls, lane, fixm);
              else nsa_tile<2>(SLOT(k), SLOT(k) + 64 * TS, q, acc, m, l, slope2, g1, t, s0, 1, wl, ls, imp_row, 0, carry, lane, nullptr, fixm);
            }
          }
        }
      }
      {
        float lt = l; lt += __shfl_xor(lt, 16); lt += __shfl_xor(lt, 32);
        const float gt = sigmoid_f(GL[mrow * 48 + h * 3 + br] + p.o_bg[h * 3 + br]);
        const float sc = lt > 0.f ? gt / lt : 0.f;
#pragma unroll
        for (int dt = 0; dt < 4; ++dt) {
          const uint2 pv = totl[dt * 64];
          const float r0 = bf2f(pv.x & 0xffff) + acc[dt][0] * sc, r1 = bf2f(pv.x >> 16) + acc[dt][1] * sc;
          const float r2 = bf2f(pv.y & 0xffff) + acc[dt][2] * sc, r3 = bf2f(pv.y >> 16) + acc[dt][3] * sc;
          if (br == 1) {
            uint2 o2; o2.x = pack2(r0, r1); o2.y = pack2(r2, r3);
            totl[dt * 64] = o2;
          } else {
            const int col = h * 64 + dt * 16 + gk * 4;
            const uint2 zz = *(const uint2*)(U + mrow * LDQ + 2048 + col);
            const float z0 = bf2f(zz.x & 0xffff), z1 = bf2f(zz.x >> 16), z2 = bf2f(zz.y & 0xffff), z3 = bf2f(zz.y >> 16);
            uint2 ov;
            ov.x = pack2(r0 * silu_f(z0), r1 * silu_f(z1));
            ov.y = pack2(r2 * silu_f(z2), r3 * silu_f(z3));
            *(uint2*)(Y + mrow * DM + col) = ov;
          }
        }
      }
    }
#undef SLOT
#undef LD1
#undef ST1
#undef CMP_LD
#undef SRC_S0
#undef BR_LD
  }
}

__device__ __forceinline__ void final_norm(const Params& p) {
  const int lane = TIDX & 63, wave = TIDX >> 6;
  const int nrw = gridDim.x * NWAVE;
  for (int row = BIDX * NWAVE + wave; row < MTOK; row += 2 * nrw) {
    const bool two = (row + nrw < MTOK);
    float4* xr0 = (float4*)(p.out + (size_t)row * DM);
    float4* xr1 = (float4*)(p.out + (size_t)(two ? row + nrw : row) * DM);
    float4 v0[4], v1[4];
    float s0 = 0.f, s1 = 0.f;
#pragma unroll
    for (int i = 0; i < 4; ++i) { v0[i] = xr0[lane + 64 * i]; v1[i] = xr1[lane + 64 * i]; }
#pragma unroll
    for (int i = 0; i < 4; ++i) {
      s0 += v0[i].x * v0[i].x + v0[i].y * v0[i].y + v0[i].z * v0[i].z + v0[i].w * v0[i].w;
      s1 += v1[i].x * v1[i].x + v1[i].y * v1[i].y + v1[i].z * v1[i].z + v1[i].w * v1[i].w;
    }
#pragma unroll
    for (int o = 32; o >= 1; o >>= 1) { s0 += __shfl_xor(s0, o); s1 += __shfl_xor(s1, o); }
    const float r0 = rsqrtf(s0 * (1.f / DM) + 1e-6f), r1 = rsqrtf(s1 * (1.f / DM) + 1e-6f);
#pragma unroll
    for (int i = 0; i < 4; ++i) {
      const float4 gg = ((const float4*)p.fin_g)[lane + 64 * i];
      xr0[lane + 64 * i] = (float4){v0[i].x * r0 * gg.x, v0[i].y * r0 * gg.y, v0[i].z * r0 * gg.z, v0[i].w * r0 * gg.w};
      if (two) xr1[lane + 64 * i] = (float4){v1[i].x * r1 * gg.x, v1[i].y * r1 * gg.y, v1[i].z * r1 * gg.z, v1[i].w * r1 * gg.w};
    }
  }
}

#define XB_XCNT(j)  (64 * (j))
#define XB_XSUB(j)  (1024 + 64 * (j))
#define XB_XGEN(j)  (2048 + 64 * (j))
#define XB_TOP      3072
#define XB_TOPGEN   3136
#define XB_WORDS    3200
#define LAS __attribute__((address_space(3)))
__device__ __forceinline__ unsigned xb_ld(unsigned* q) { return __hip_atomic_load(q, __ATOMIC_RELAXED, __HIP_MEMORY_SCOPE_AGENT); }
__device__ __forceinline__ unsigned xb_add(unsigned* q, unsigned v) { return __hip_atomic_fetch_add(q, v, __ATOMIC_RELAXED, __HIP_MEMORY_SCOPE_AGENT); }
__device__ __forceinline__ unsigned xb_xcc_id() { return (unsigned)__builtin_amdgcn_s_getreg((3 << 11) | 20) & 0xFu; }
__device__ __forceinline__ void grid_bar(const Params& p, unsigned xcc, volatile unsigned* st) {
  asm volatile("s_waitcnt vmcnt(0)" ::: "memory");
  __syncthreads();
  if (TIDX == 0) {
    unsigned* bar = (unsigned*)(p.ws + WS_BAR);
    __builtin_amdgcn_s_waitcnt(0);
    unsigned nloc = st[0], nx = st[1];
    if (nloc == 0u) {
      const unsigned G = gridDim.x;
      for (;;) {
        unsigned sum = 0u, cnt = 0u, mine = 0u, below = 0u;
#pragma unroll
        for (unsigned j = 0; j < 16; ++j) { const unsigned c = xb_ld(&bar[XB_XCNT(j)]); sum += c; cnt += (c > 0u) ? 1u : 0u; mine = (j == xcc) ? c : mine; below += (j < xcc && c > 0u) ? 1u : 0u; }
        nloc = mine; nx = cnt; st[3] = below;
        if (sum == G) break;
        __builtin_amdgcn_s_sleep(1);
      }
      st[0] = nloc; st[1] = nx;
    }
    const unsigned old = xb_add(&bar[XB_XSUB(xcc)], 1u);
    const unsigned gen = old / nloc;
    if (old + 1u == (gen + 1u) * nloc) {
      __builtin_amdgcn_fence(__ATOMIC_RELEASE, "agent");
      asm volatile("s_waitcnt vmcnt(0)" ::: "memory");
      const unsigned og = xb_add(&bar[XB_TOP], 1u);
      const unsigned tg = og / nx;
      if (og + 1u == (tg + 1u) * nx) xb_add(&bar[XB_TOPGEN], 1u);
      else while (xb_ld(&bar[XB_TOPGEN]) == tg) __builtin_amdgcn_s_sleep(1);
      __builtin_amdgcn_fence(__ATOMIC_ACQUIRE, "agent");
      xb_add(&bar[XB_XGEN(xcc)], 1u);
      asm volatile("s_waitcnt vmcnt(0)" ::: "memory");
    } else {
      while (xb_ld(&bar[XB_XGEN(xcc)]) == gen) __builtin_amdgcn_s_sleep(1);
      __builtin_amdgcn_fence(__ATOMIC_ACQUIRE, "agent");
      asm volatile("s_waitcnt vmcnt(0)" ::: "memory");
    }
  }
  __syncthreads();
}

__device__ __forceinline__ void nsa_knorm(const Params& p) {
  if (BIDX < 64) return;
  const u16* U = (const u16*)(p.ws + WS_QK);
  uint32_t* km = (uint32_t*)(p.ws + WS_KMAX);
  const int tid = TIDX, lane = tid & 63, wave = tid >> 6;
  float mx = 0.f;
  for (int row = (BIDX - 64) * NWAVE + wave; row < MTOK; row += (gridDim.x - 64) * NWAVE) {
    const uint4 v = *(const uint4*)(U + (size_t)row * LDQ + 1536 + lane * 8);
    const float a0 = bf2f(v.x & 0xffff), a1 = bf2f(v.x >> 16), a2 = bf2f(v.y & 0xffff), a3 = bf2f(v.y >> 16);
    const float a4 = bf2f(v.z & 0xffff), a5 = bf2f(v.z >> 16), a6 = bf2f(v.w & 0xffff), a7 = bf2f(v.w >> 16);
    float ss = a0 * a0 + a1 * a1 + a2 * a2 + a3 * a3 + a4 * a4 + a5 * a5 + a6 * a6 + a7 * a7;
    ss += __shfl_xor(ss, 1); ss += __shfl_xor(ss, 2); ss += __shfl_xor(ss, 4);
    mx = fmaxf(mx, ss);
  }
  if ((lane & 7) == 0) atomicMax(&km[8 + (lane >> 3)], __float_as_uint(mx));
}

__global__ void __launch_bounds__(NTHR, 2) mega(Params p_in) {
  Params p = p_in;
  p.pad = __builtin_amdgcn_readfirstlane((int)threadIdx.x >> 6);
  extern __shared__ __attribute__((aligned(16))) unsigned char lds_raw[];
  u16* lds = (u16*)lds_raw;
  const unsigned xcc = xb_xcc_id();
  volatile unsigned* bst = (volatile unsigned*)(lds_raw + 147456);
  if (threadIdx.x < 4) bst[threadIdx.x] = 0u;
  __syncthreads();
  if (p_in.coop && threadIdx.x == 0) bst[2] = xb_add((unsigned*)(p_in.ws + WS_BAR) + XB_XCNT(xcc), 1u);
  __syncthreads();
  cg::grid_group grid = cg::this_grid();
  if (p_in.coop == 2) grid.sync();
#define PH_ON(k) (p.ph_lo <= (k) && (k) <= p.ph_hi)
#define PH_SYNC(k) if (p.coop && p.ph_lo <= (k) && (k) < p.ph_hi) grid_bar(p, xcc, bst);
  if (PH_ON(0)) {
    rms_rows_fl(p, (float*)lds);
    conv_t(p, (u16*)(p.ws + WS_WT0), p.e_win, 1024, 4104, 4352, 0);
    conv_t(p, (u16*)(p.ws + WS_WT1), p.o_win, 1024, 3632, 3840, 1);
    conv_t(p, (u16*)(p.ws + WS_WO0), p.e_wout, 1024, 1024, 1024, 2);
    conv_t(p, (u16*)(p.ws + WS_WO1), p.o_wout, 1024, 1024, 1024, 2);
    conv_t(p, (u16*)(p.ws + WS_W1K), p.o_wk1, 2048, 256, 256, 2);
    conv_t(p, (u16*)(p.ws + WS_W1V), p.o_wv1, 2048, 256, 256, 2);
    conv_t(p, (u16*)(p.ws + WS_W2K), p.o_wk2, 256, 64, 256, 2);
    conv_t(p, (u16*)(p.ws + WS_W2V), p.o_wv2, 256, 64, 256, 2);
    pe_partial(p);
    if (BIDX == 0 && TIDX < 32) ((uint32_t*)(p.ws + WS_KMAX))[TIDX] = 0u;
    for (int i = BIDX * NTHR + TIDX; i < MTOK; i += gridDim.x * NTHR) ((float*)(p.ws + WS_SSQ))[i] = 0.f;
  }
  PH_SYNC(0)
  if (PH_ON(1)) gemm_inproj(p, 0, lds, 0);
  PH_SYNC(1)
  if (PH_ON(2)) {
    fox_scan(p, (float*)lds); ret_stepA(p); fox_knorm(p);
    if (BIDX == gridDim.x - 1) {
      for (int i = TIDX; i < 512; i += NTHR) {
        const float* part = (const float*)(p.ws + WS_PEP);
        float sum = 0.f;
        for (int kc = 0; kc < 16; ++kc) sum += part[((i >> 8) * 16 + kc) * 256 + (i & 255)];
        ((float*)(p.ws + WS_PEB))[i] = sum;
      }
    }
  }
  PH_SYNC(2)
  if (PH_ON(3)) { ret_stepB(p); fox_phase(p, lds); }
  PH_SYNC(3)
  if (PH_ON(4)) ret_stepC(p, lds);
  PH_SYNC(4)
  if (PH_ON(5)) gemm_outproj(p, 0, lds);
  PH_SYNC(5)
  if (PH_ON(7)) gemm_inproj(p, 1, lds, 0);
  PH_SYNC(7)
  if (PH_ON(8)) { gemm_cmp1(p, lds); gemm_inproj(p, 1, lds, 1); nsa_knorm(p); }
  PH_SYNC(8)
  if (PH_ON(10)) nsa_phase(p, lds);
  PH_SYNC(10)
  if (PH_ON(11)) gemm_outproj(p, 1, lds);
  PH_SYNC(11)
  if (PH_ON(12)) final_norm(p);
}

extern "C" void kernel_launch(void* const* d_in, const int* in_sizes, int n_in, void* d_out, int out_size, void* d_ws,
                              size_t ws_size, hipStream_t stream) {
  static int grid_blocks = 0;
  if (!grid_blocks) {
    int dev = 0, cus = 0, per_cu = 0;
    hipGetDevice(&dev);
    hipDeviceGetAttribute(&cus, hipDeviceAttributeMultiprocessorCount, dev);
    hipFuncSetAttribute((const void*)mega, hipFuncAttributeMaxDynamicSharedMemorySize, LDS_BYTES);
    hipOccupancyMaxActiveBlocksPerMultiprocessor(&per_cu, (const void*)mega, NTHR, LDS_BYTES);
    if (per_cu < 1) per_cu = 1;
    if (per_cu > 1) per_cu = 1;
    grid_blocks = cus * per_cu;
    (void)hipGetLastError();
  }
  Params p{};
  p.x = (const float*)d_in[0]; p.e_ng = (const float*)d_in[1]; p.e_win = (const float*)d_in[2];
  p.e_bf = (const float*)d_in[3]; p.e_gn = (const float*)d_in[4]; p.e_wout = (const float*)d_in[5];
  p.o_ng = (const float*)d_in[6]; p.o_win = (const float*)d_in[7]; p.o_bg = (const float*)d_in[8];
  p.o_pek = (const float*)d_in[9]; p.o_pev = (const float*)d_in[10]; p.o_wk1 = (const float*)d_in[11];
  p.o_wk2 = (const float*)d_in[12]; p.o_wv1 = (const float*)d_in[13]; p.o_wv2 = (const float*)d_in[14];
  p.o_wout = (const float*)d_in[15]; p.fin_g = (const float*)d_in[16];
  p.out = (float*)d_out; p.ws = (unsigned char*)d_ws;
#if ONE_LAUNCH
  p.ph_lo = 0; p.ph_hi = NPHASE - 1; p.coop = 1;
  (void)hipMemsetAsync((unsigned char*)d_ws + WS_BAR, 0, 16384, stream);
  void* args[] = {&p};
  hipError_t e = hipLaunchCooperativeKernel((const void*)mega, dim3(grid_blocks), dim3(NTHR), args, LDS_BYTES, stream);
  if (e != hipSuccess) fprintf(stderr, "cooperative launch failed: %s (grid %d)\n", hipGetErrorString(e), grid_blocks);
#else
  for (int ph = 0; ph < NPHASE; ++ph) {
    p.ph_lo = ph; p.ph_hi = ph; p.coop = 0;
    hipLaunchKernelGGL(mega, dim3(grid_blocks), dim3(NTHR), LDS_BYTES, stream, p);
  }
#endif
}
```

Measured before the change: 2.144 ms.

## Replace GEMM phases with pipelined direct-to-LDS MFMA engine and tweak attention scheduling

Adds a templated GEMM engine that uses global_load_lds to stream tiles straight into swizzled shared memory. It double-buffers K-steps with explicit waitcnt and barriers, and prefetches the next tile across units. Out-projection, compressed-K/V first stage and gate-logit GEMMs now use it with per-use epilogue functors. Separately, the attention tiles load all K/V fragments before issuing MFMAs under raised priority, and the NSA work queue grabs two units per atomic to halve its synchronisation. The cost is a large amount of hand-scheduled code whose correctness depends on exact wait counts and barrier pairing.

```diff
diff --git a/kernel.hip b/kernel.hip
--- a/kernel.hip
+++ b/kernel.hip
@@ -280,6 +280,306 @@
     pb[i] = (uint32_t)((tid >> 3) + 64 * i) * (rowstrideB) + (tid & 7) * 8; \
   }
 
+namespace pg8 {
+#define PG8_LAS __attribute__((address_space(3)))
+typedef unsigned short bf16_t;
+typedef unsigned u32x4 __attribute__((ext_vector_type(4)));
+constexpr int BM = 256, BK = 64, HALF = 128, HTB = HALF * BK * 2, STAGE_BYTES = 8 * HTB;
+__device__ __forceinline__ int lds_byte(int r, int c) { const int st = (r >> 4) * 2 + (c >> 5), rr = r & 15, cc = c & 31, ob = rr * 64 + cc * 2; return st * 1024 + (ob ^ (((ob >> 9) & 1) << 5)); }
+__device__ __forceinline__ void stage_rc(int b, int& R, int& C) { const int st = b / 1024, sb = b % 1024, swz = sb ^ (((sb >> 9) & 1) << 5); R = (st >> 1) * 16 + swz / 64; C = (st & 1) * 32 + (swz % 64) / 2; }
+__device__ __forceinline__ int perm32(int rho) { const int n = rho >> 4, i = rho & 15; return 8 * (i >> 2) + 4 * n + (i & 3); }
+struct Unit { int pm, pn; };
+struct Gemm { const bf16_t* A; const bf16_t* Bt; int M, N, K; };
+template <class Epi, class Sched>
+__device__ __forceinline__ void gemm_phase(PG8_LAS unsigned char* lds, const Gemm g, const Sched& S, const Epi& E, const int tid) {
+    const int wid = __builtin_amdgcn_readfirstlane(tid >> 6), lane = tid & 63, wr = wid >> 2, wc = wid & 3, fr = lane & 15, fq = lane >> 4;
+    const int K = g.K, nt = K / BK;
+    const int pA = S.pitchA(K), pB = S.pitchB(K);
+    unsigned voffA[2], voffB[2];
+#pragma unroll
+    for (int i = 0; i < 2; ++i) { int R, C; stage_rc(tid * 16 + i * 8192, R, C); const int Rb = Epi::PERM ? ((R & ~31) + perm32(R & 31)) : R;
+        voffA[i] = (unsigned)(R * pA + C) * 2u; voffB[i] = (unsigned)(Rb * pB + C) * 2u; }
+    const size_t kstepA = S.kstepA(), kstepB = (size_t)(BK * 2);
+    const size_t hstepA = (size_t)HALF * pA * 2, hstepB = (size_t)HALF * pB * 2;
+    const unsigned ldsw = (unsigned)wid * 1024u;
+    const int aoff = lds_byte(wr * 64 + fr, fq * 8), boff = lds_byte(wc * 32 + fr, fq * 8);
+#define PG8_SA(b, h) (((b) * 2 + (h)) * HTB)
+#define PG8_SB(b, h) ((4 + (b) * 2 + (h)) * HTB)
+#define PG8_STAGE(bufoff, gbase, voff) do { _Pragma("unroll") for (int _i = 0; _i < 2; ++_i) \
+        __builtin_amdgcn_global_load_lds((const unsigned*)((const char*)(gbase) + (voff)[_i]), (PG8_LAS unsigned*)(lds + (bufoff) + ldsw + _i * 8192), 16, 0, 0); } while (0)
+#define PG8_LDA(dst, b, h) do { _Pragma("unroll") for (int m = 0; m < 4; ++m) _Pragma("unroll") for (int k = 0; k < 2; ++k) dst[m][k] = *(const PG8_LAS bf16x8*)(lds + PG8_SA(b, h) + aoff + m * 2048 + k * 1024); } while (0)
+#define PG8_LDB(dst, b, h) do { _Pragma("unroll") for (int n = 0; n < 2; ++n) _Pragma("unroll") for (int k = 0; k < 2; ++k) dst[n][k] = *(const PG8_LAS bf16x8*)(lds + PG8_SB(b, h) + boff + n * 2048 + k * 1024); } while (0)
+#define PG8_MMA(ai, bj, At, Bt) do { __builtin_amdgcn_s_setprio(1); _Pragma("unroll") for (int m = 0; m < 4; ++m) _Pragma("unroll") for (int n = 0; n < 2; ++n) _Pragma("unroll") for (int k = 0; k < 2; ++k) \
+        acc[ai][bj][m][n] = __builtin_amdgcn_mfma_f32_16x16x32_bf16(Bt[n][k], At[m][k], acc[ai][bj][m][n], 0, 0, 0); __builtin_amdgcn_s_setprio(0); } while (0)
+#define PG8_WAIT_V(n) asm volatile("s_waitcnt vmcnt(" #n ")" ::: "memory")
+#define PG8_WAIT_L(n) asm volatile("s_waitcnt lgkmcnt(" #n ")" ::: "memory")
+#define PG8_BAR __builtin_amdgcn_s_barrier()
+#define PG8_SCHED __builtin_amdgcn_sched_barrier(0)
+    Unit cur, nxt; int ui = 0;
+    if (!S.next(0, cur)) return;
+    f32x4 acc[2][2][4][2];
+#pragma unroll
+    for (int a = 0; a < 2; ++a)
+#pragma unroll
+        for (int b = 0; b < 2; ++b)
+#pragma unroll
+            for (int m = 0; m < 4; ++m)
+#pragma unroll
+                for (int n = 0; n < 2; ++n) acc[a][b][m][n] = (f32x4){0.f, 0.f, 0.f, 0.f};
+    bf16x8 At[4][2], B0[2][2], B1[2][2];
+    const char* cA = S.baseA(g, cur); const char* cB = S.baseB(g, cur);
+    S.a_ready(cur);
+    PG8_STAGE(PG8_SB(0, 0), cB, voffB); PG8_STAGE(PG8_SA(0, 0), cA, voffA); PG8_STAGE(PG8_SB(0, 1), cB + hstepB, voffB); PG8_STAGE(PG8_SA(0, 1), cA + hstepA, voffA);
+    if (wr == 1) PG8_BAR;
+    PG8_WAIT_V(4); PG8_BAR;
+    PG8_STAGE(PG8_SB(1, 0), cB + kstepB, voffB); PG8_STAGE(PG8_SA(1, 0), cA + kstepA, voffA); PG8_STAGE(PG8_SB(1, 1), cB + hstepB + kstepB, voffB);
+    PG8_WAIT_V(6); PG8_BAR;
+    for (;;) {
+        const bool has_next = S.next(ui + 1, nxt);
+        const char* nA = has_next ? S.baseA(g, nxt) : cA; const char* nB = has_next ? S.baseB(g, nxt) : cB;
+        for (int t = 0; t < nt; t += 2) {
+            const bool last = (t == nt - 2);
+            const char* a1 = cA + (size_t)(t + 1) * kstepA;
+            const char* a2 = last ? nA : cA + (size_t)(t + 2) * kstepA; const char* b2 = last ? nB : cB + (size_t)(t + 2) * kstepB;
+            const char* a3 = a2 + kstepA; const char* b3 = b2 + kstepB;
+            if (last && has_next) S.a_ready(nxt);
+            PG8_LDB(B0, 0, 0); PG8_SCHED; PG8_LDA(At, 0, 0); PG8_STAGE(PG8_SA(1, 1), a1 + hstepA, voffA);
+            PG8_WAIT_L(8); PG8_BAR; PG8_WAIT_L(0); PG8_MMA(0, 0, At, B0); PG8_BAR; PG8_SCHED;
+            PG8_LDB(B1, 0, 1); PG8_STAGE(PG8_SB(0, 0), b2, voffB);
+            PG8_BAR; PG8_WAIT_L(0); PG8_MMA(0, 1, At, B1); PG8_BAR;
+            PG8_LDA(At, 0, 1); PG8_STAGE(PG8_SA(0, 0), a2, voffA);
+            PG8_BAR; PG8_WAIT_L(0); PG8_MMA(1, 0, At, B0); PG8_BAR; PG8_SCHED;
+            PG8_STAGE(PG8_SB(0, 1), b2 + hstepB, voffB);
+            PG8_WAIT_V(6); PG8_BAR; PG8_MMA(1, 1, At, B1); PG8_BAR;
+            PG8_LDB(B0, 1, 0); PG8_SCHED; PG8_LDA(At, 1, 0); PG8_STAGE(PG8_SA(0, 1), a2 + hstepA, voffA);
+            PG8_WAIT_L(8); PG8_BAR; PG8_WAIT_L(0); PG8_MMA(0, 0, At, B0); PG8_BAR; PG8_SCHED;
+            PG8_LDB(B1, 1, 1); PG8_STAGE(PG8_SB(1, 0), b3, voffB);
+            PG8_BAR; PG8_WAIT_L(0); PG8_MMA(0, 1, At, B1); PG8_BAR;
+            PG8_LDA(At, 1, 1); PG8_STAGE(PG8_SA(1, 0), a3, voffA);
+            PG8_BAR; PG8_WAIT_L(0); PG8_MMA(1, 0, At, B0); PG8_BAR; PG8_SCHED;
+            PG8_STAGE(PG8_SB(1, 1), b3 + hstepB, voffB);
+            PG8_WAIT_V(6); PG8_BAR; PG8_MMA(1, 1, At, B1); PG8_BAR;
+        }
+        if constexpr (!Epi::AFTER_DRAIN) { E(acc, cur, wr, wc, fr, fq); S.done(cur); }
+        if (!has_next) break;
+#pragma unroll
+        for (int a = 0; a < 2; ++a)
+#pragma unroll
+            for (int b = 0; b < 2; ++b)
+#pragma unroll
+                for (int m = 0; m < 4; ++m)
+#pragma unroll
+                    for (int n = 0; n < 2; ++n) acc[a][b][m][n] = (f32x4){0.f, 0.f, 0.f, 0.f};
+        cur = nxt; cA = nA; cB = nB; ++ui;
+    }
+    PG8_WAIT_V(0);
+    if (wr == 0) PG8_BAR;
+    PG8_BAR;
+    if constexpr (Epi::AFTER_DRAIN) { E.fused(acc, cur, wr, wc, fr, fq, lds, wid, lane); S.done(cur); }
+#undef PG8_SA
+#undef PG8_SB
+#undef PG8_STAGE
+#undef PG8_LDA
+#undef PG8_LDB
+#undef PG8_MMA
+#undef PG8_WAIT_V
+#undef PG8_WAIT_L
+#undef PG8_BAR
+#undef PG8_SCHED
+}
+}
+
+struct OrdTiles {
+  int xcd, lrank, nloc, NTn, cmap;
+  __device__ __forceinline__ int pitchA(int K) const { return K; }
+  __device__ __forceinline__ int pitchB(int K) const { return K; }
+  __device__ __forceinline__ size_t kstepA() const { return 128; }
+  __device__ __forceinline__ const char* baseA(const pg8::Gemm& g, const pg8::Unit& u) const { return (const char*)g.A + (size_t)u.pm * 256 * g.K * 2; }
+  __device__ __forceinline__ const char* baseB(const pg8::Gemm& g, const pg8::Unit& u) const { return (const char*)g.Bt + (size_t)u.pn * 256 * g.K * 2; }
+  __device__ __forceinline__ bool next(int i, pg8::Unit& u) const {
+    const int q = lrank + i * nloc; if (q >= 16 * NTn) return false;
+    u.pm = xcd * 16 + q / NTn; const int j = q % NTn; u.pn = (cmap && j >= 6) ? j + 2 : j; return true;
+  }
+  __device__ __forceinline__ void a_ready(const pg8::Unit&) const {}
+  __device__ __forceinline__ void done(const pg8::Unit&) const {}
+};
+struct EpiQK {
+  static constexpr bool PERM = true, AFTER_DRAIN = false;
+  u16* QK; const float* ssq; int layer;
+  __device__ __forceinline__ void operator()(const f32x4 (&acc)[2][2][4][2], const pg8::Unit& u, int wr, int wc, int fr, int fq) const {
+    const int row0 = u.pm * 256 + wr * 64 + fr, col0 = u.pn * 256 + wc * 32 + 8 * fq;
+#pragma unroll
+    for (int ai = 0; ai < 2; ++ai)
+#pragma unroll
+      for (int m = 0; m < 4; ++m) {
+        const int row = row0 + ai * 128 + m * 16;
+        const float rs = layer ? rsqrtf(ssq[row] * (1.f / DM) + 1e-6f) : 1.f;
+        u16* rowp = QK + (size_t)row * LDQ + col0;
+#pragma unroll
+        for (int bj = 0; bj < 2; ++bj) {
+          const f32x4 v0 = acc[ai][bj][m][0] * rs, v1 = acc[ai][bj][m][1] * rs;
+          uint4 w; w.x = pack2(v0[0], v0[1]); w.y = pack2(v0[2], v0[3]); w.z = pack2(v1[0], v1[1]); w.w = pack2(v1[2], v1[3]);
+          *(uint4*)(rowp + bj * 128) = w;
+        }
+      }
+  }
+};
+struct OrdTilesT {
+  int xcd, lrank, nloc, NTt, layer;
+  __device__ __forceinline__ int pitchA(int K) const { return K; }
+  __device__ __forceinline__ int pitchB(int K) const { return K; }
+  __device__ __forceinline__ size_t kstepA() const { return 128; }
+  __device__ __forceinline__ const char* baseA(const pg8::Gemm& g, const pg8::Unit& u) const { return (const char*)g.A + (size_t)u.pm * 256 * g.K * 2; }
+  __device__ __forceinline__ const char* baseB(const pg8::Gemm& g, const pg8::Unit& u) const { return (const char*)g.Bt + (size_t)u.pn * 256 * g.K * 2; }
+  __device__ __forceinline__ bool next(int i, pg8::Unit& u) const {
+    const int q = lrank + i * nloc; if (q >= 16 * NTt) return false;
+    u.pn = xcd * 16 + q / NTt; const int j = q % NTt;
+    u.pm = layer ? 12 + j : (j < 4 ? 12 + j : 2 + j);
+    return true;
+  }
+  __device__ __forceinline__ void a_ready(const pg8::Unit&) const {}
+  __device__ __forceinline__ void done(const pg8::Unit&) const {}
+};
+struct EpiVT {
+  static constexpr bool PERM = true, AFTER_DRAIN = false;
+  u16* VT; const float* ssq; int layer;
+  __device__ __forceinline__ void operator()(const f32x4 (&acc)[2][2][4][2], const pg8::Unit& u, int wr, int wc, int fr, int fq) const {
+    const int n0 = u.pm * 256 + wr * 64 + fr, m0 = u.pn * 256 + wc * 32 + 8 * fq;
+    const bool kr = (layer == 0) && (u.pm < 12);
+#pragma unroll
+    for (int ai = 0; ai < 2; ++ai)
+#pragma unroll
+      for (int m = 0; m < 4; ++m) {
+        const int n = n0 + ai * 128 + m * 16;
+        const int trow = kr ? n - 512 : n - 3072;
+        const float lg2 = kr ? log1pf(-exp2f(-5.f - (float)((n - 1536) >> 6))) * LOG2E : 0.f;
+        u16* rowp = VT + (size_t)trow * MTOK + m0;
+#pragma unroll
+        for (int bj = 0; bj < 2; ++bj) {
+          const int mc = m0 + bj * 128;
+          float sc[8];
+          if (layer) {
+            const float4 q0 = *(const float4*)(ssq + mc), q1 = *(const float4*)(ssq + mc + 4);
+            sc[0] = rsqrtf(q0.x * (1.f / DM) + 1e-6f); sc[1] = rsqrtf(q0.y * (1.f / DM) + 1e-6f); sc[2] = rsqrtf(q0.z * (1.f / DM) + 1e-6f); sc[3] = rsqrtf(q0.w * (1.f / DM) + 1e-6f);
+            sc[4] = rsqrtf(q1.x * (1.f / DM) + 1e-6f); sc[5] = rsqrtf(q1.y * (1.f / DM) + 1e-6f); sc[6] = rsqrtf(q1.z * (1.f / DM) + 1e-6f); sc[7] = rsqrtf(q1.w * (1.f / DM) + 1e-6f);
+          } else {
+#pragma unroll
+            for (int e = 0; e < 8; ++e) sc[e] = kr ? 0.125f * ex2(lg2 * (float)(127 - ((mc + e) & 127))) : 1.f;
+          }
+          const f32x4 v0 = acc[ai][bj][m][0], v1 = acc[ai][bj][m][1];
+          uint4 w; w.x = pack2(v0[0] * sc[0], v0[1] * sc[1]); w.y = pack2(v0[2] * sc[2], v0[3] * sc[3]);
+          w.z = pack2(v1[0] * sc[4], v1[1] * sc[5]); w.w = pack2(v1[2] * sc[6], v1[3] * sc[7]);
+          *(uint4*)(rowp + bj * 128) = w;
+        }
+      }
+  }
+};
+struct OrdCmp {
+  int bid; const u16* U; const u16* W1K; const u16* W1V;
+  __device__ __forceinline__ bool next(int i, pg8::Unit& u) const { if (i > 0 || bid >= 64) return false; u.pm = bid & 31; u.pn = bid >> 5; return true; }
+  __device__ __forceinline__ void a_ready(const pg8::Unit&) const {}
+  __device__ __forceinline__ void done(const pg8::Unit&) const {}
+  __device__ __forceinline__ int pitchA(int) const { return 16 * LDQ; }
+  __device__ __forceinline__ int pitchB(int K) const { return K; }
+  __device__ __forceinline__ size_t kstepA() const { return (size_t)LDQ * 2; }
+  __device__ __forceinline__ const char* baseA(const pg8::Gemm&, const pg8::Unit& u) const {
+    const int r0 = u.pm * 256, bg = r0 >> 9, c0 = r0 & 511, b = bg >> 2, g4 = bg & 3;
+    return (const char*)(U + (size_t)(b * SEQ + c0 * 16) * LDQ + 1024 + u.pn * 256 + g4 * 64);
+  }
+  __device__ __forceinline__ const char* baseB(const pg8::Gemm&, const pg8::Unit& u) const { return (const char*)(u.pn ? W1V : W1K); }
+};
+struct EpiCmp1 {
+  static constexpr bool PERM = true, AFTER_DRAIN = false;
+  u16* Hc; const float* peb;
+  __device__ __forceinline__ void operator()(const f32x4 (&acc)[2][2][4][2], const pg8::Unit& u, int wr, int wc, int fr, int fq) const {
+    const int row0 = u.pm * 256 + wr * 64 + fr, col0 = wc * 32 + 8 * fq, kv = u.pn;
+    u16* H = Hc + (size_t)kv * 8192 * 256;
+#pragma unroll
+    for (int bj = 0; bj < 2; ++bj) {
+      const float4 b0 = *(const float4*)(peb + kv * 256 + col0 + bj * 128), b1 = *(const float4*)(peb + kv * 256 + col0 + bj * 128 + 4);
+#pragma unroll
+      for (int ai = 0; ai < 2; ++ai)
+#pragma unroll
+        for (int m = 0; m < 4; ++m) {
+          const int row = row0 + ai * 128 + m * 16;
+          const f32x4 v0 = acc[ai][bj][m][0], v1 = acc[ai][bj][m][1];
+          float o[8] = {silu_f(v0[0] + b0.x), silu_f(v0[1] + b0.y), silu_f(v0[2] + b0.z), silu_f(v0[3] + b0.w),
+                        silu_f(v1[0] + b1.x), silu_f(v1[1] + b1.y), silu_f(v1[2] + b1.z), silu_f(v1[3] + b1.w)};
+          if ((row & 511) == 511) {
+#pragma unroll
+            for (int e = 0; e < 8; ++e) o[e] = 0.f;
+          }
+          uint4 w; w.x = pack2(o[0], o[1]); w.y = pack2(o[2], o[3]); w.z = pack2(o[4], o[5]); w.w = pack2(o[6], o[7]);
+          *(uint4*)(H + (size_t)row * 256 + col0 + bj * 128) = w;
+        }
+    }
+  }
+};
+struct OrdGL {
+  int bid;
+  __device__ __forceinline__ bool next(int i, pg8::Unit& u) const { if (i > 0 || bid < 64 || bid >= 192) return false; u.pm = bid - 64; u.pn = 14; return true; }
+  __device__ __forceinline__ void a_ready(const pg8::Unit&) const {}
+  __device__ __forceinline__ void done(const pg8::Unit&) const {}
+  __device__ __forceinline__ int pitchA(int K) const { return K; }
+  __device__ __forceinline__ int pitchB(int K) const { return K; }
+  __device__ __forceinline__ size_t kstepA() const { return 128; }
+  __device__ __forceinline__ const char* baseA(const pg8::Gemm& g, const pg8::Unit& u) const { return (const char*)g.A + (size_t)u.pm * 256 * g.K * 2; }
+  __device__ __forceinline__ const char* baseB(const pg8::Gemm& g, const pg8::Unit& u) const { return (const char*)g.Bt + (size_t)u.pn * 256 * g.K * 2; }
+};
+struct EpiGL {
+  static constexpr bool PERM = false, AFTER_DRAIN = false;
+  float* F; const float* ssq;
+  __device__ __forceinline__ void operator()(const f32x4 (&acc)[2][2][4][2], const pg8::Unit& u, int wr, int wc, int fr, int fq) const {
+    const int row0 = u.pm * 256 + wr * 64 + fr, col0 = wc * 32 + 4 * fq;
+#pragma unroll
+    for (int ai = 0; ai < 2; ++ai)
+#pragma unroll
+      for (int m = 0; m < 4; ++m) {
+        const int row = row0 + ai * 128 + m * 16;
+        const float rs = rsqrtf(ssq[row] * (1.f / DM) + 1e-6f);
+#pragma unroll
+        for (int n = 0; n < 2; ++n) {
+          const int col = col0 + n * 16;
+          if (col < 48) { const f32x4 a = acc[ai][0][m][n] * rs; *(float4*)(F + (size_t)row * 48 + col) = (float4){a[0], a[1], a[2], a[3]}; }
+        }
+      }
+  }
+};
+struct EpiRes {
+  static constexpr bool PERM = false, AFTER_DRAIN = false;
+  const float* res; float* out; u16* hb; float* ssq; const float* g; int layer;
+  __device__ __forceinline__ void operator()(const f32x4 (&acc)[2][2][4][2], const pg8::Unit& u, int wr, int wc, int fr, int fq) const {
+    const int row0 = u.pm * 256 + wr * 64 + fr, col0 = u.pn * 256 + wc * 32 + 4 * fq;
+#pragma unroll
+    for (int ai = 0; ai < 2; ++ai)
+#pragma unroll
+      for (int m = 0; m < 4; ++m) {
+        const int row = row0 + ai * 128 + m * 16;
+        float sq = 0.f;
+#pragma unroll
+        for (int bj = 0; bj < 2; ++bj)
+#pragma unroll
+          for (int n = 0; n < 2; ++n) {
+            const int col = col0 + bj * 128 + n * 16;
+            const float4 r = *(const float4*)(res + (size_t)row * DM + col);
+            const f32x4 a = acc[ai][bj][m][n];
+            const float4 v = (float4){r.x + a[0], r.y + a[1], r.z + a[2], r.w + a[3]};
+            *(float4*)(out + (size_t)row * DM + col) = v;
+            if (layer == 0) {
+              const float4 gg = *(const float4*)(g + col);
+              uint2 hv; hv.x = pack2(v.x * gg.x, v.y * gg.y); hv.y = pack2(v.z * gg.z, v.w * gg.w);
+              *(uint2*)(hb + (size_t)row * DM + col) = hv;
+              sq += v.x * v.x + v.y * v.y + v.z * v.z + v.w * v.w;
+            }
+          }
+        if (layer == 0) {
+          sq += __shfl_xor(sq, 16); sq += __shfl_xor(sq, 32);
+          if (fq == 0) atomicAdd(ssq + row, sq);
+        }
+      }
+  }
+};
+
 __device__ __forceinline__ void gemm_inproj(const Params& p, int layer, u16* lds, int part) {
   const u16* A = (const u16*)(p.ws + WS_HBF);
   const u16* Bt = (const u16*)(p.ws + (layer ? WS_WT1 : WS_WT0));
@@ -297,15 +597,28 @@
     const int c0 = __builtin_amdgcn_readfirstlane((int)cw.x), c1 = __builtin_amdgcn_readfirstlane((int)cw.y);
     const int c2 = __builtin_amdgcn_readfirstlane((int)cw.z), c3 = __builtin_amdgcn_readfirstlane((int)cw.w);
     if (c1 == 8 && c0 * 8 == (int)gridDim.x) { xcd = c3; lrank = c2; } }
-  const int qbeg = part ? bid - 64 : lrank, qend = part ? (bid >= 64 ? 128 : -(1 << 20)) : 16 * NT, qstep = part ? (int)gridDim.x - 64 : nloc;
+  if (part == 0) {
+    const pg8::Gemm gg{(const pg8::bf16_t*)A, (const pg8::bf16_t*)Bt, MTOK, 0, DM};
+    const OrdTiles ord{xcd, lrank, nloc, 12, 0};
+    const EpiQK epi{QK, (const float*)(p.ws + WS_SSQ), layer};
+    pg8::gemm_phase(( __attribute__((address_space(3))) unsigned char*)lds, gg, ord, epi, tid);
+    const pg8::Gemm gt{(const pg8::bf16_t*)Bt, (const pg8::bf16_t*)A, 0, MTOK, DM};
+    const OrdTilesT ordt{xcd, lrank, nloc, layer ? 2 : 6, layer};
+    const EpiVT epit{VT, (const float*)(p.ws + WS_SSQ), layer};
+    pg8::gemm_phase(( __attribute__((address_space(3))) unsigned char*)lds, gt, ordt, epit, tid);
+    return;
+  }
+  const int NTs = layer ? 2 : 6;
+#define SPEC_NT(j) (layer ? 12 + (j) : ((j) < 2 ? 6 + (j) : 10 + (j)))
+  const int qbeg = part ? bid - 64 : lrank, qend = part ? (bid >= 64 ? 128 : -(1 << 20)) : 16 * NTs, qstep = part ? (int)gridDim.x - 64 : nloc;
   bool primed = false;
   for (int q = qbeg; q < qend; q += qstep) {
-    const int mt = part ? q : xcd * 16 + q / NT, nt = part ? NT : q % NT;
+    const int mt = part ? q : xcd * 16 + q / NTs, nt = part ? NT : SPEC_NT(q % NTs);
     const int m0 = mt * 256, n0 = nt * 256;
     const int qn = q + qstep;
     const bool has_next = (part == 0) && (qn < qend);
-    const u16* Abn = has_next ? A + (size_t)((xcd * 16 + qn / NT) * 256) * DM : nullptr;
-    const u16* Bbn = has_next ? Bt + (size_t)((qn % NT) * 256) * DM : nullptr;
+    const u16* Abn = has_next ? A + (size_t)((xcd * 16 + qn / NTs) * 256) * DM : nullptr;
+    const u16* Bbn = has_next ? Bt + (size_t)(SPEC_NT(qn % NTs) * 256) * DM : nullptr;
     const int mw = m0 + wpa * 128, nw = n0 + wpb * 64;
     const int seg = nw >> 7;
     int mode;
@@ -403,57 +716,17 @@
 }
 
 __device__ __forceinline__ void gemm_outproj(const Params& p, int layer, u16* lds) {
-  const u16* A = (const u16*)(p.ws + WS_Y);
-  const u16* Bt = (const u16*)(p.ws + (layer ? WS_WO1 : WS_WO0));
-  const float* res = layer ? p.out : p.x;
-  float* out = p.out;
-  u16* hb_out = (u16*)(p.ws + WS_HBF);
-  float* ssq_g = (float*)(p.ws + WS_SSQ);
-  const int tid = TIDX, lane = tid & 63, wave = tid >> 6, l16 = lane & 15, gk = lane >> 4;
-  const int wpa = wave >> 2, wpb = wave & 3;
+  const int tid = TIDX;
   const int bid = BIDX;
   int xcd = bid & 7, nloc = (int)gridDim.x >> 3, lrank = bid >> 3;
   { const uint4 cw = *(const uint4*)((const unsigned char*)lds + 147456);
     const int c0 = __builtin_amdgcn_readfirstlane((int)cw.x), c1 = __builtin_amdgcn_readfirstlane((int)cw.y);
     const int c2 = __builtin_amdgcn_readfirstlane((int)cw.z), c3 = __builtin_amdgcn_readfirstlane((int)cw.w);
     if (c1 == 8 && c0 * 8 == (int)gridDim.x) { xcd = c3; lrank = c2; } }
-  bool primed = false;
-  for (int q = lrank; q < 16 * 4; q += nloc) {
-    const int mt = xcd * 16 + (q >> 2), nt = q & 3;
-    const int m0 = mt * 256, n0 = nt * 256;
-    const int qn = q + nloc;
-    const bool has_next = qn < 16 * 4;
-    const u16* Abn = has_next ? A + (size_t)((xcd * 16 + (qn >> 2)) * 256) * DM : nullptr;
-    const u16* Bbn = has_next ? Bt + (size_t)((qn & 3) * 256) * DM : nullptr;
-    GEMM_OFFS(DM, DM)
-    f32x4 acc[8][4];
-    gemm_mainloop<true>(p, A + (size_t)m0 * DM, pa, Bt + (size_t)n0 * DM, pb, 64, 16, lds, acc, primed, Abn, Bbn);
-    primed = has_next;
-    const int tid2 = TIDX, lane2 = tid2 & 63, wave2 = tid2 >> 6, l16b = lane2 & 15, gkb = lane2 >> 4;
-    const int mw = m0 + (wave2 >> 2) * 128, nw = n0 + (wave2 & 3) * 64;
-#pragma unroll
-    for (int i = 0; i < 8; ++i) {
-      const int m = mw + i * 16 + l16b;
-      float sq = 0.f;
-#pragma unroll
-      for (int j = 0; j < 4; ++j) {
-        const int n = nw + j * 16 + gkb * 4;
-        const float4 r = *(const float4*)(res + (size_t)m * DM + n);
-        const float4 v = (float4){r.x + acc[i][j][0], r.y + acc[i][j][1], r.z + acc[i][j][2], r.w + acc[i][j][3]};
-        *(float4*)(out + (size_t)m * DM + n) = v;
-        if (layer == 0) {
-          const float4 gg = *(const float4*)(p.o_ng + n);
-          uint2 hb; hb.x = pack2(v.x * gg.x, v.y * gg.y); hb.y = pack2(v.z * gg.z, v.w * gg.w);
-          *(uint2*)(hb_out + (size_t)m * DM + n) = hb;
-          sq += v.x * v.x + v.y * v.y + v.z * v.z + v.w * v.w;
-        }
-      }
-      if (layer == 0) {
-        sq += __shfl_xor(sq, 16); sq += __shfl_xor(sq, 32);
-        if (gkb == 0) atomicAdd(ssq_g + m, sq);
-      }
-    }
-  }
+  const pg8::Gemm gg{(const pg8::bf16_t*)(p.ws + WS_Y), (const pg8::bf16_t*)(p.ws + (layer ? WS_WO1 : WS_WO0)), MTOK, DM, DM};
+  const OrdTiles ord{xcd, lrank, nloc, 4, 0};
+  const EpiRes epi{layer ? p.out : p.x, p.out, (u16*)(p.ws + WS_HBF), (float*)(p.ws + WS_SSQ), p.o_ng, layer};
+  pg8::gemm_phase((__attribute__((address_space(3))) unsigned char*)lds, gg, ord, epi, tid);
 }
 
 __device__ __forceinline__ void gemm_cmp2_tile(const Params& p, u16* lds, int kv, int mt) {
@@ -514,44 +787,15 @@
 }
 
 __device__ __forceinline__ void gemm_cmp1(const Params& p, u16* lds) {
-  const u16* U = (const u16*)(p.ws + WS_QK);
-  const float* peb = (const float*)(p.ws + WS_PEB);
-  const int tid = TIDX, lane = tid & 63, wave = tid >> 6, l16 = lane & 15, gk = lane >> 4;
-  const int wpa = wave >> 2, wpb = wave & 3;
-  for (int tile = BIDX; tile < 64; tile += gridDim.x) {
-    const int kv = tile >> 5, mt = tile & 31;
-    const int m0 = mt * 256;
-    const u16* Bt = (const u16*)(p.ws + (kv ? WS_W1V : WS_W1K));
-    u16* Hc = (u16*)(p.ws + WS_HC) + (size_t)kv * 8192 * 256;
-    uint32_t pa[4], pb[4];
-#pragma unroll
-    for (int i = 0; i < 4; ++i) {
-      const int row = (tid >> 3) + 64 * i, kc = tid & 7;
-      const int r = m0 + row, bg = r >> 9, cc = r & 511, b = bg >> 2, g = bg & 3;
-      int tok0 = cc * 16; if (tok0 > SEQ - 32) tok0 = SEQ - 32;
-      pa[i] = (uint32_t)(b * SEQ + tok0) * LDQ + 1024 + kv * 256 + g * 64 + kc * 8;
-      pb[i] = (uint32_t)row * 2048 + kc * 8;
-    }
-    f32x4 acc[8][4];
-    gemm_mainloop<true>(p, U, pa, Bt, pb, LDQ, 32, lds, acc);
-    const int tid2 = TIDX, lane2 = tid2 & 63, wave2 = tid2 >> 6;
-    const int mw = m0 + (wave2 >> 2) * 128, nw = (wave2 & 3) * 64;
-#pragma unroll
-    for (int i = 0; i < 8; ++i)
-#pragma unroll
-      for (int j = 0; j < 4; ++j) {
-        const int n = nw + j * 16 + (lane2 >> 4) * 4;
-        const int m = mw + i * 16 + (lane2 & 15);
-        const float4 bb = *(const float4*)(peb + kv * 256 + n);
-        float v0 = silu_f(acc[i][j][0] + bb.x), v1 = silu_f(acc[i][j][1] + bb.y);
-        float v2 = silu_f(acc[i][j][2] + bb.z), v3 = silu_f(acc[i][j][3] + bb.w);
-        if ((m & 511) == 511) { v0 = v1 = v2 = v3 = 0.f; }
-        uint2 o; o.x = pack2(v0, v1); o.y = pack2(v2, v3);
-        *(uint2*)(Hc + (size_t)m * 256 + n) = o;
-      }
+  const int tid = TIDX, bid = BIDX;
+  const pg8::Gemm gg{nullptr, nullptr, 8192, 256, 2048};
+  const OrdCmp ord{bid, (const u16*)(p.ws + WS_QK), (const u16*)(p.ws + WS_W1K), (const u16*)(p.ws + WS_W1V)};
+  const EpiCmp1 epi{(u16*)(p.ws + WS_HC), (const float*)(p.ws + WS_PEB)};
+  pg8::gemm_phase((__attribute__((address_space(3))) unsigned char*)lds, gg, ord, epi, tid);
+  if (bid < 64) {
     __threadfence_block();
     __syncthreads();
-    gemm_cmp2_tile(p, lds, kv, mt);
+    gemm_cmp2_tile(p, lds, bid >> 5, bid & 31);
   }
 }
 
@@ -564,13 +808,17 @@
 __device__ __forceinline__ void qk_tile(const u16* sK, const bf16x8 (&q)[2], f32x4 (&s)[4], int l16, int gk) {
 #pragma unroll
   for (int kt = 0; kt < 4; ++kt) s[kt] = (f32x4){0.f, 0.f, 0.f, 0.f};
+  bf16x8 kf[2][4];
 #pragma unroll
   for (int ks = 0; ks < 2; ++ks)
 #pragma unroll
-    for (int kt = 0; kt < 4; ++kt) {
-      bf16x8 kf = *(const bf16x8*)(sK + (kt * 16 + l16) * TS + ks * 32 + gk * 8);
-      s[kt] = MFMA(kf, q[ks], s[kt]);
-    }
+    for (int kt = 0; kt < 4; ++kt) kf[ks][kt] = *(const bf16x8*)(sK + (kt * 16 + l16) * TS + ks * 32 + gk * 8);
+  __builtin_amdgcn_s_setprio(1);
+#pragma unroll
+  for (int ks = 0; ks < 2; ++ks)
+#pragma unroll
+    for (int kt = 0; kt < 4; ++kt) s[kt] = MFMA(kf[ks][kt], q[ks], s[kt]);
+  __builtin_amdgcn_s_setprio(0);
 }
 __device__ __forceinline__ void pv_tile(const u16* sV, const float (&pp)[4][4], f32x4 (&o)[4], int l16, int gk) {
   bf16x8 pf[2];
@@ -581,13 +829,17 @@
     t.z = pack2(pp[2 * ks2 + 1][0], pp[2 * ks2 + 1][1]); t.w = pack2(pp[2 * ks2 + 1][2], pp[2 * ks2 + 1][3]);
     pf[ks2] = *(bf16x8*)&t;
   }
+  bf16x8 vf[4][2];
 #pragma unroll
   for (int dt = 0; dt < 4; ++dt)
 #pragma unroll
-    for (int ks2 = 0; ks2 < 2; ++ks2) {
-      const bf16x8 vf = *(const bf16x8*)(sV + (dt * 16 + l16) * TS + ks2 * 32 + gk * 8);
-      o[dt] = MFMA(vf, pf[ks2], o[dt]);
-    }
+    for (int ks2 = 0; ks2 < 2; ++ks2) vf[dt][ks2] = *(const bf16x8*)(sV + (dt * 16 + l16) * TS + ks2 * 32 + gk * 8);
+  __builtin_amdgcn_s_setprio(1);
+#pragma unroll
+  for (int dt = 0; dt < 4; ++dt)
+#pragma unroll
+    for (int ks2 = 0; ks2 < 2; ++ks2) o[dt] = MFMA(vf[dt][ks2], pf[ks2], o[dt]);
+  __builtin_amdgcn_s_setprio(0);
 }
 
 __device__ __forceinline__ void fox_phase(const Params& p, u16* lds) {
@@ -884,6 +1136,12 @@
 #pragma unroll
     for (int r = 0; r < 4; ++r) { xv[kt][r] = fmaf(s[kt][r], scale2, sk[kt * 4 + r]); mx = fmaxf(mx, xv[kt][r]); }
   if (fixm) {
+    bf16x8 vf[4][2];
+#pragma unroll
+    for (int dt = 0; dt < 4; ++dt)
+#pragma unroll
+      for (int ks2 = 0; ks2 < 2; ++ks2) vf[dt][ks2] = *(const bf16x8*)(sV + (dt * 16 + l16) * TS + ks2 * 32 + gk * 8);
+    __builtin_amdgcn_sched_barrier(0);
     const float offf = c0 - m;
     float rsf = 0.f;
 #pragma unroll
@@ -891,7 +1149,20 @@
 #pragma unroll
       for (int r = 0; r < 4; ++r) { xv[kt][r] = ex2(xv[kt][r] + offf); rsf += xv[kt][r]; }
     l += rsf;
-    pv_tile(sV, xv, acc, l16, gk);
+    bf16x8 pf[2];
+#pragma unroll
+    for (int ks2 = 0; ks2 < 2; ++ks2) {
+      uint4 tt;
+      tt.x = pack2(xv[2 * ks2][0], xv[2 * ks2][1]); tt.y = pack2(xv[2 * ks2][2], xv[2 * ks2][3]);
+      tt.z = pack2(xv[2 * ks2 + 1][0], xv[2 * ks2 + 1][1]); tt.w = pack2(xv[2 * ks2 + 1][2], xv[2 * ks2 + 1][3]);
+      pf[ks2] = *(bf16x8*)&tt;
+    }
+    __builtin_amdgcn_s_setprio(1);
+#pragma unroll
+    for (int dt = 0; dt < 4; ++dt)
+#pragma unroll
+      for (int ks2 = 0; ks2 < 2; ++ks2) acc[dt] = MFMA(vf[dt][ks2], pf[ks2], acc[dt]);
+    __builtin_amdgcn_s_setprio(0);
     return;
   }
   mx += c0;
@@ -1018,11 +1289,13 @@
   const int BIG = 1 << 30;
   int* uslot = ulist + 128;
   unsigned* uctr = (unsigned*)(p.ws + WS_KMAX) + 24;
-  for (;;) {
-    __syncthreads();
-    if (tid == 0) uslot[0] = (int)atomicAdd(uctr, 1u);
-    __syncthreads();
-    const int unit = uslot[0];
+  for (int tick = 0;; ++tick) {
+    if ((tick & 1) == 0) {
+      __syncthreads();
+      if (tid == 0) uslot[0] = (int)atomicAdd(uctr, 2u);
+      __syncthreads();
+    }
+    const int unit = uslot[0] + (tick & 1);
     if (unit >= 4096) break;
     const int bg = unit & 15, qh = 255 - (unit >> 4), b = bg >> 2, g = bg & 3;
     const int t0 = qh * 32, qb = t0 >> 6, t = t0 + 16 * qt + l16;
@@ -1061,7 +1334,6 @@
     float* imp_row = imp + (hd * 32 + 16 * qt + l16) * IMPS;
     float carry = 0.f;
     uint4 rk0, rk1, rk2, rk3, rv0, rv1, rv2, rv3;
-    u16* impbase_unused = nullptr; (void)impbase_unused;
 #define SLOT(k) (lds + (k) * (128 * TS))
 #define LD1(k, kp, ks_, vp, vs_) { rk##k = *(const uint4*)((kp) + (long)(tid >> 3) * (ks_) + (tid & 7) * 8); rv##k = *(const uint4*)((vp) + (long)(tid >> 3) * (vs_) + (tid & 7) * 8); }
 #define ST1(k) { *(uint4*)(SLOT(k) + (tid >> 3) * TS + (tid & 7) * 8) = rk##k; TILE_STV_(SLOT(k) + 64 * TS, rv##k) }
@@ -1408,7 +1680,16 @@
   PH_SYNC(5)
   if (PH_ON(7)) gemm_inproj(p, 1, lds, 0);
   PH_SYNC(7)
-  if (PH_ON(8)) { gemm_cmp1(p, lds); gemm_inproj(p, 1, lds, 1); nsa_knorm(p); }
+  if (PH_ON(8)) {
+    gemm_cmp1(p, lds);
+    {
+      const pg8::Gemm gg{(const pg8::bf16_t*)(p.ws + WS_HBF), (const pg8::bf16_t*)(p.ws + WS_WT1), MTOK, 0, DM};
+      const OrdGL ord{(int)BIDX};
+      const EpiGL epi{(float*)(p.ws + WS_GL), (const float*)(p.ws + WS_SSQ)};
+      pg8::gemm_phase((__attribute__((address_space(3))) unsigned char*)lds, gg, ord, epi, TIDX);
+    }
+    nsa_knorm(p);
+  }
   PH_SYNC(8)
   if (PH_ON(10)) nsa_phase(p, lds);
   PH_SYNC(10)
```

New measurement: 1.930 ms. 9.9% less time.
